# Optimization experiments

Hardware: AMD Instinct MI355X
Metric: run time of the kernel (lower is better)

Reference implementation:

```python
"""Hybrid autoregressive decoder trunk with DEPTH identical layers. Each layer computes
  h = h + RMSNorm_post_mix(Mixer(RMSNorm_pre_mix(h)))
  h = h + RMSNorm_post_ffn(ConvGLU(RMSNorm_pre_ffn(h)))
Mixer: one combined input projection whose columns are split among
  A) sliding-window (128) grouped-query softmax attention with learned per-head sinks and
     partial rotary (first quarter of each head dim, theta 500000), computed in banded 128-blocks;
  B) gated DeltaNet (delta rule with per-head exponential decay), short causal depthwise conv
     on q/k/v, L2-normalised q/k, gated per-head RMSNorm output, chunked form (chunk 64);
  plus two per-channel sigmoid gate vectors (one per branch). Each branch is projected to
  D_MODEL, gated, summed, then passed through one output projection.
ConvGLU: combined up-projection -> causal depthwise conv (width 3) -> SiLU(gate) * up -> down.
Inputs: x (BATCH, SEQ, D_MODEL) f32; positions (BATCH, SEQ) int32; per-layer weights stacked
on a leading DEPTH axis. Output: (BATCH, SEQ, D_MODEL).
"""
import numpy as np
import jax, jax.numpy as jnp
from jax import lax

D_MODEL = 2048
BATCH = 8
SEQ = 4096
DEPTH = 4

ATTN_HEADS = 16
ATTN_KV_HEADS = 4
ATTN_GROUP = ATTN_HEADS // ATTN_KV_HEADS
ATTN_HEAD_DIM = 128
WINDOW = 128
ATTN_BLOCK = 128
ROPE_THETA = 500000.0
ROT_DIM = ATTN_HEAD_DIM // 4
DN_HEADS = 16
DN_KEY_DIM = 128
DN_VALUE_DIM = 128
DN_CONV = 4
DN_CHUNK = 64
D_FF = 11 * D_MODEL // 4
FFN_CONV = 3
EPS = 1e-6

ATTN_Q_W = ATTN_HEADS * ATTN_HEAD_DIM
ATTN_KV_W = ATTN_KV_HEADS * ATTN_HEAD_DIM
DN_K_W = DN_HEADS * DN_KEY_DIM
DN_V_W = DN_HEADS * DN_VALUE_DIM
DN_QKV_W = 2 * DN_K_W + DN_V_W
IN_SPLITS = (ATTN_Q_W, ATTN_KV_W, ATTN_KV_W, DN_QKV_W, DN_HEADS, DN_HEADS, DN_V_W, D_MODEL, D_MODEL)
IN_WIDTH = sum(IN_SPLITS)


def rms_norm(x, w):
    xf = x.astype(jnp.float32)
    y = xf * lax.rsqrt(jnp.mean(xf * xf, axis=-1, keepdims=True) + EPS)
    return (y * w.astype(jnp.float32)).astype(x.dtype)


def l2_norm(x):
    return x * lax.rsqrt(jnp.sum(x * x, axis=-1, keepdims=True) + EPS)


def causal_depthwise_conv(x, w):
    k_width = w.shape[0]
    s = x.shape[1]
    xp = jnp.pad(x, ((0, 0), (k_width - 1, 0), (0, 0)))
    y = xp[:, 0:s] * w[0]
    for j in range(1, k_width):
        y = y + xp[:, j:j + s] * w[j]
    return y


def rope_tables(positions):
    inv_freq = ROPE_THETA ** (-jnp.arange(0, ROT_DIM, 2, dtype=jnp.float32) / ROT_DIM)
    ang = positions.astype(jnp.float32)[..., None] * inv_freq
    return jnp.cos(ang)[:, :, None, :], jnp.sin(ang)[:, :, None, :]


def partial_rope(x, cos, sin):
    half = ROT_DIM // 2
    x1 = x[..., :half].astype(jnp.float32)
    x2 = x[..., half:ROT_DIM].astype(jnp.float32)
    r1 = (x1 * cos - x2 * sin).astype(x.dtype)
    r2 = (x2 * cos + x1 * sin).astype(x.dtype)
    return jnp.concatenate([r1, r2, x[..., ROT_DIM:]], axis=-1)


def sliding_window_attention(q, k, v, sinks):
    b, s = q.shape[0], q.shape[1]
    nb = s // ATTN_BLOCK
    qb = q.reshape(b, nb, ATTN_BLOCK, ATTN_KV_HEADS, ATTN_GROUP, ATTN_HEAD_DIM).transpose(1, 0, 2, 3, 4, 5)

    def band(t):
        tb = t.reshape(b, nb, ATTN_BLOCK, ATTN_KV_HEADS, ATTN_HEAD_DIM)
        prev = jnp.concatenate([jnp.zeros_like(tb[:, :1]), tb[:, :-1]], axis=1)
        return jnp.concatenate([prev, tb], axis=2).transpose(1, 0, 2, 3, 4)

    kb, vb = band(k), band(v)
    r = jnp.arange(ATTN_BLOCK)[:, None]
    c = jnp.arange(2 * ATTN_BLOCK)[None, :]
    dist = r + ATTN_BLOCK - c
    in_band = (dist >= 0) & (dist < WINDOW)
    sink = sinks.astype(jnp.float32).reshape(ATTN_KV_HEADS, ATTN_GROUP)[None, :, :, None, None]
    scale = ATTN_HEAD_DIM ** -0.5

    def one_block(args):
        qi, ki, vi, bi = args
        logits = jnp.einsum('bqkgd,bckd->bkgqc', qi, ki).astype(jnp.float32) * scale
        valid = in_band & ((bi * ATTN_BLOCK - ATTN_BLOCK + c) >= 0)
        logits = jnp.where(valid, logits, -jnp.inf)
        m = jnp.maximum(jnp.max(logits, axis=-1, keepdims=True), sink)
        p = jnp.exp(logits - m)
        denom = jnp.sum(p, axis=-1, keepdims=True) + jnp.exp(sink - m)
        return jnp.einsum('bkgqc,bckd->bqkgd', (p / denom).astype(vi.dtype), vi)

    out = lax.map(one_block, (qb, kb, vb, jnp.arange(nb)))
    return out.transpose(1, 0, 2, 3, 4, 5).reshape(b, s, ATTN_Q_W)


def gated_delta_rule(q, k, v, beta, g):
    b, s, h, _ = q.shape
    nc = s // DN_CHUNK
    q = l2_norm(q) * (DN_KEY_DIM ** -0.5)
    k = l2_norm(k)

    def chunks(t):
        return t.reshape(b, nc, DN_CHUNK, h, t.shape[-1]).transpose(0, 1, 3, 2, 4)

    q, k, v = chunks(q), chunks(k), chunks(v)
    beta = beta.reshape(b, nc, DN_CHUNK, h).transpose(0, 1, 3, 2)
    g = jnp.cumsum(g.reshape(b, nc, DN_CHUNK, h).transpose(0, 1, 3, 2), axis=-1)
    tri = jnp.tril(jnp.ones((DN_CHUNK, DN_CHUNK), dtype=bool))
    strict = jnp.tril(jnp.ones((DN_CHUNK, DN_CHUNK), dtype=bool), -1)
    decay = jnp.exp(jnp.where(tri, g[..., :, None] - g[..., None, :], -jnp.inf))
    kk = jnp.einsum('bnhid,bnhjd->bnhij', k, k)
    a_mat = jnp.where(strict, beta[..., :, None] * kk * decay, 0.0)
    eye = jnp.eye(DN_CHUNK, dtype=jnp.float32)
    t_inv = lax.linalg.triangular_solve(eye + a_mat, jnp.broadcast_to(eye, a_mat.shape),
                                        left_side=True, lower=True, unit_diagonal=True)
    u = jnp.einsum('bnhij,bnhjd->bnhid', t_inv, v * beta[..., None])
    w = jnp.einsum('bnhij,bnhjd->bnhid', t_inv, k * (beta * jnp.exp(g))[..., None])
    qk = jnp.where(tri, jnp.einsum('bnhid,bnhjd->bnhij', q, k) * decay, 0.0)

    def step(state, inp):
        qc, kc, uc, wc, gc, qkc = inp
        v_new = uc - jnp.einsum('bhcd,bhde->bhce', wc, state)
        o = (jnp.einsum('bhcd,bhde->bhce', qc * jnp.exp(gc)[..., None], state)
             + jnp.einsum('bhij,bhje->bhie', qkc, v_new))
        g_last = gc[..., -1]
        state = (state * jnp.exp(g_last)[..., None, None]
                 + jnp.einsum('bhcd,bhce->bhde', kc * jnp.exp(g_last[..., None] - gc)[..., None], v_new))
        return state, o

    xs = tuple(jnp.moveaxis(t, 1, 0) for t in (q, k, u, w, g, qk))
    state0 = jnp.zeros((b, h, DN_KEY_DIM, DN_VALUE_DIM), jnp.float32)
    _, o = lax.scan(step, state0, xs)
    return o.transpose(1, 0, 3, 2, 4).reshape(b, s, h, DN_VALUE_DIM)


def hybrid_mixer(xn, cos, sin, w_in, sinks, dn_conv_w, dn_a_log, dn_dt_bias, dn_norm_w,
                 w_branch_attn, w_branch_dn, w_out):
    b, s, _ = xn.shape
    proj = xn @ w_in
    idx = np.cumsum(IN_SPLITS)[:-1].tolist()
    q_a, k_a, v_a, qkv_d, b_d, a_d, z_d, g_a, g_d = jnp.split(proj, idx, axis=-1)

    q_a = partial_rope(q_a.reshape(b, s, ATTN_HEADS, ATTN_HEAD_DIM), cos, sin)
    k_a = partial_rope(k_a.reshape(b, s, ATTN_KV_HEADS, ATTN_HEAD_DIM), cos, sin)
    v_a = v_a.reshape(b, s, ATTN_KV_HEADS, ATTN_HEAD_DIM)
    o_a = sliding_window_attention(q_a, k_a, v_a, sinks)

    qkv_d = jax.nn.silu(causal_depthwise_conv(qkv_d, dn_conv_w)).astype(jnp.float32)
    q_d, k_d, v_d = jnp.split(qkv_d, [DN_K_W, 2 * DN_K_W], axis=-1)
    beta = jax.nn.sigmoid(b_d.astype(jnp.float32))
    g = -jnp.exp(dn_a_log.astype(jnp.float32)) * jax.nn.softplus(b_d.dtype.type(1) * a_d.astype(jnp.float32) + dn_dt_bias.astype(jnp.float32))
    o_d = gated_delta_rule(q_d.reshape(b, s, DN_HEADS, DN_KEY_DIM), k_d.reshape(b, s, DN_HEADS, DN_KEY_DIM),
                           v_d.reshape(b, s, DN_HEADS, DN_VALUE_DIM), beta, g)
    z = z_d.reshape(b, s, DN_HEADS, DN_VALUE_DIM).astype(jnp.float32)
    o_d = (o_d * lax.rsqrt(jnp.mean(o_d * o_d, axis=-1, keepdims=True) + EPS)
           * dn_norm_w.astype(jnp.float32) * jax.nn.silu(z))
    o_d = o_d.reshape(b, s, DN_V_W).astype(xn.dtype)

    y = jax.nn.sigmoid(g_a) * (o_a @ w_branch_attn) + jax.nn.sigmoid(g_d) * (o_d @ w_branch_dn)
    return y @ w_out


def conv_glu_ffn(xn, w_up, conv_w, conv_b, w_down):
    u = causal_depthwise_conv(xn @ w_up, conv_w) + conv_b
    gate, val = jnp.split(u, 2, axis=-1)
    return (jax.nn.silu(gate) * val) @ w_down


def setup_inputs(seed: int = 0) -> dict:
    key = jax.random.key(seed)
    ks = jax.random.split(key, 20)
    f32 = jnp.float32
    L, D = DEPTH, D_MODEL

    def normal(k, shape, scale):
        return jax.random.normal(k, shape, f32) * scale

    def gain(k, shape):
        return 1.0 + 0.02 * jax.random.normal(k, shape, f32)

    x = normal(ks[0], (BATCH, SEQ, D), 1.0)
    positions = (jax.random.randint(ks[1], (BATCH, 1), 0, 4096, dtype=jnp.int32)
                 + jnp.arange(SEQ, dtype=jnp.int32)[None, :])
    dt = jnp.exp(jax.random.uniform(ks[7], (L, DN_HEADS), f32, np.log(1e-3), np.log(1e-1)))
    return {
        "x": x,
        "positions": positions,
        "norm_mix_pre": gain(ks[2], (L, D)),
        "w_in": normal(ks[3], (L, D, IN_WIDTH), D ** -0.5),
        "attn_sinks": normal(ks[4], (L, ATTN_HEADS), 1.0),
        "dn_conv_w": normal(ks[5], (L, DN_CONV, DN_QKV_W), DN_CONV ** -0.5),
        "dn_a_log": jnp.log(jax.random.uniform(ks[6], (L, DN_HEADS), f32, 1.0, 16.0)),
        "dn_dt_bias": dt + jnp.log(-jnp.expm1(-dt)),
        "dn_norm_w": gain(ks[8], (L, DN_VALUE_DIM)),
        "w_branch_attn": normal(ks[9], (L, ATTN_Q_W, D), ATTN_Q_W ** -0.5),
        "w_branch_dn": normal(ks[10], (L, DN_V_W, D), DN_V_W ** -0.5),
        "w_out": normal(ks[11], (L, D, D), D ** -0.5),
        "norm_mix_post": gain(ks[12], (L, D)),
        "norm_ffn_pre": gain(ks[13], (L, D)),
        "w_ffn_up": normal(ks[14], (L, D, 2 * D_FF), D ** -0.5),
        "ffn_conv_w": normal(ks[15], (L, FFN_CONV, 2 * D_FF), FFN_CONV ** -0.5),
        "ffn_conv_b": normal(ks[16], (L, 2 * D_FF), 0.01),
        "w_ffn_down": normal(ks[17], (L, D_FF, D), D_FF ** -0.5),
        "norm_ffn_post": gain(ks[18], (L, D)),
    }


def reference(x, positions, norm_mix_pre, w_in, attn_sinks, dn_conv_w, dn_a_log, dn_dt_bias, dn_norm_w,
              w_branch_attn, w_branch_dn, w_out, norm_mix_post, norm_ffn_pre, w_ffn_up, ffn_conv_w,
              ffn_conv_b, w_ffn_down, norm_ffn_post):
    cos, sin = rope_tables(positions)
    h = x
    for l in range(DEPTH):
        xn = rms_norm(h, norm_mix_pre[l])
        mix = hybrid_mixer(xn, cos, sin, w_in[l], attn_sinks[l], dn_conv_w[l], dn_a_log[l], dn_dt_bias[l],
                           dn_norm_w[l], w_branch_attn[l], w_branch_dn[l], w_out[l])
        h = h + rms_norm(mix, norm_mix_post[l])
        xf = rms_norm(h, norm_ffn_pre[l])
        f = conv_glu_ffn(xf, w_ffn_up[l], ffn_conv_w[l], ffn_conv_b[l], w_ffn_down[l])
        h = h + rms_norm(f, norm_ffn_post[l])
    return h
```

## Files before the change

kernel.hip:

```cpp
#include <hip/hip_runtime.h>
#include <cstdio>
#include <cstdint>

#ifndef MK_ONE_LAUNCH
#define MK_ONE_LAUNCH 1
#endif

typedef __bf16 bf16x2n_t __attribute__((ext_vector_type(2)));
typedef float f32x2n_t __attribute__((ext_vector_type(2)));
__device__ __forceinline__ unsigned pk2(float lo, float hi) { f32x2n_t v = {lo, hi}; return __builtin_bit_cast(unsigned, __builtin_convertvector(v, bf16x2n_t)); }
__device__ __forceinline__ float bf_lo(unsigned w) { return __uint_as_float(w << 16); }
__device__ __forceinline__ float bf_hi(unsigned w) { return __uint_as_float(w & 0xffff0000u); }
__device__ __forceinline__ float bf1(unsigned short h) { return __uint_as_float(((unsigned)h) << 16); }
__device__ __forceinline__ float sigmoidf_(float x) { return 1.0f / (1.0f + __expf(-x)); }
__device__ __forceinline__ float siluf_(float x) { return x / (1.0f + __expf(-x)); }

namespace pg8 {
#define PG8_LAS __attribute__((address_space(3)))
typedef unsigned short bf16_t;
typedef short bf16x8 __attribute__((ext_vector_type(8)));
typedef float f32x4 __attribute__((ext_vector_type(4)));
typedef unsigned u32x4 __attribute__((ext_vector_type(4)));
constexpr int BM = 256, BK = 64, HALF = 128, HTB = HALF * BK * 2  , STAGE_BYTES = 8 * HTB, NXCD = 8, WGM = 8;

__host__ __device__ __forceinline__ int lds_byte(int r, int c) { const int st = (r >> 4) * 2 + (c >> 5), rr = r & 15, cc = c & 31, ob = rr * 64 + cc * 2; return st * 1024 + (ob ^ (((ob >> 9) & 1) << 5)); }
__host__ __device__ __forceinline__ void stage_rc(int b, int& R, int& C) { const int st = b / 1024, sb = b % 1024, swz = sb ^ (((sb >> 9) & 1) << 5); R = (st >> 1) * 16 + swz / 64; C = (st & 1) * 32 + (swz % 64) / 2; }
__host__ __device__ __forceinline__ int perm32(int rho) { const int n = rho >> 4, i = rho & 15; return 8 * (i >> 2) + 4 * n + (i & 3); }

struct Unit { int pm, pn; };
struct Gemm { const bf16_t* A; const bf16_t* Bt; int M, N, K; };

struct StaticOrder {
    int nM, nN, nwg, G, c;
    __host__ __device__ void init(int M, int N, int G_, int c_) { nM = M / BM; nN = N / BM; nwg = nM * nN; G = G_; c = c_; }
    __host__ __device__ bool next(int i, Unit& u) const {
        const long L = (long)i * G + c; if (L >= nwg) return false;
        int wgid = (int)L; { const int q = nwg / NXCD, r = nwg % NXCD, xcd = wgid % NXCD, off = wgid / NXCD; wgid = (xcd < r ? xcd * (q + 1) : r * (q + 1) + (xcd - r) * q) + off; }
        const int nig = WGM * nN, gid = wgid / nig, fm = gid * WGM, gsz = (nM - fm) < WGM ? (nM - fm) : WGM;
        u.pm = fm + ((wgid % nig) % gsz); u.pn = (wgid % nig) / gsz; return true;
    }
    __device__ __forceinline__ void a_ready(const Unit&) const {}
    __device__ __forceinline__ void done(const Unit&) const {}
};

__device__ __forceinline__ u32x4 pack8v(const f32x4 v0, const f32x4 v1) { u32x4 w; w.x = pk2(v0[0], v0[1]); w.y = pk2(v0[2], v0[3]); w.z = pk2(v1[0], v1[1]); w.w = pk2(v1[2], v1[3]); return w; }
__device__ __forceinline__ void unpack8v(const u32x4 w, f32x4& v0, f32x4& v1) { v0[0] = bf_lo(w.x); v0[1] = bf_hi(w.x); v0[2] = bf_lo(w.y); v0[3] = bf_hi(w.y); v1[0] = bf_lo(w.z); v1[1] = bf_hi(w.z); v1[2] = bf_lo(w.w); v1[3] = bf_hi(w.w); }

struct EpiPlain {
    static constexpr bool PERM = true, AFTER_DRAIN = false;
    bf16_t* O; int ldc;
    __device__ __forceinline__ void operator()(const f32x4 (&acc)[2][2][4][2], const Unit& u, int wr, int wc, int fr, int fq) const {
        const int row0 = u.pm * BM + wr * 64 + fr, col0 = u.pn * BM + wc * 32 + 8 * fq;
#pragma unroll
        for (int ai = 0; ai < 2; ++ai)
#pragma unroll
            for (int m = 0; m < 4; ++m) { bf16_t* rowp = O + (size_t)(row0 + ai * HALF + m * 16) * ldc + col0;
#pragma unroll
                for (int bj = 0; bj < 2; ++bj) *(u32x4*)(rowp + bj * HALF) = pack8v(acc[ai][bj][m][0], acc[ai][bj][m][1]); }
    }
};

struct EpiInProj {
    static constexpr bool PERM = true, AFTER_DRAIN = false;
    bf16_t *QA, *KA, *VA, *QKVD, *ZD, *GA, *GD; float* BAf; const float* rope;
    __device__ __forceinline__ void operator()(const f32x4 (&acc)[2][2][4][2], const Unit& u, int wr, int wc, int fr, int fq) const {
        const int pn = u.pn; const int row0 = u.pm * BM + wr * 64 + fr;
        if (pn == 60) {
            if (wc == 0) {
#pragma unroll
                for (int ai = 0; ai < 2; ++ai)
#pragma unroll
                    for (int m = 0; m < 4; ++m) { float* p = BAf + (size_t)(row0 + ai * HALF + m * 16) * 32 + 8 * fq; *(f32x4*)p = acc[ai][0][m][0]; *(f32x4*)(p + 4) = acc[ai][0][m][1]; }
            }
            return;
        }
        bf16_t* base; int ldc, colt; bool rope_on = false;
        if (pn < 8) { base = QA; ldc = 2048; colt = pn * 256; rope_on = true; }
        else if (pn < 10) { base = KA; ldc = 512; colt = (pn - 8) * 256; rope_on = true; }
        else if (pn < 12) { base = VA; ldc = 512; colt = (pn - 10) * 256; }
        else if (pn < 36) { base = QKVD; ldc = 6144; colt = (pn - 12) * 256; }
        else if (pn < 44) { base = ZD; ldc = 2048; colt = (pn - 36) * 256; }
        else if (pn < 52) { base = GA; ldc = 2048; colt = (pn - 44) * 256; }
        else { base = GD; ldc = 2048; colt = (pn - 52) * 256; }
        const int col0 = colt + wc * 32 + 8 * fq;
        const bool do_rope = rope_on && (wc == 0);
        const float sg = (fq < 2) ? -1.f : 1.f;
#pragma unroll
        for (int ai = 0; ai < 2; ++ai)
#pragma unroll
            for (int m = 0; m < 4; ++m) { const int row = row0 + ai * HALF + m * 16; bf16_t* rowp = base + (size_t)row * ldc + col0;
                f32x4 c0 = {1.f, 1.f, 1.f, 1.f}, c1 = c0, s0 = {0.f, 0.f, 0.f, 0.f}, s1 = s0;
                if (do_rope) { const float* rp = rope + (size_t)row * 32 + 8 * (fq & 1); c0 = *(const f32x4*)rp; c1 = *(const f32x4*)(rp + 4); s0 = *(const f32x4*)(rp + 16); s1 = *(const f32x4*)(rp + 20); }
#pragma unroll
                for (int bj = 0; bj < 2; ++bj) { f32x4 v0 = acc[ai][bj][m][0], v1 = acc[ai][bj][m][1];
                    if (do_rope) { f32x4 p0, p1;
#pragma unroll
                        for (int e = 0; e < 4; ++e) { p0[e] = __shfl_xor(v0[e], 32); p1[e] = __shfl_xor(v1[e], 32); }
                        v0 = v0 * c0 + sg * (p0 * s0); v1 = v1 * c1 + sg * (p1 * s1); }
                    *(u32x4*)(rowp + bj * HALF) = pack8v(v0, v1); } }
    }
};

template <int MODE> struct EpiGate {
    static constexpr bool PERM = true, AFTER_DRAIN = false;
    bf16_t* Y; const bf16_t* G;
    __device__ __forceinline__ void operator()(const f32x4 (&acc)[2][2][4][2], const Unit& u, int wr, int wc, int fr, int fq) const {
        const int row0 = u.pm * BM + wr * 64 + fr, col0 = u.pn * BM + wc * 32 + 8 * fq;
#pragma unroll
        for (int ai = 0; ai < 2; ++ai)
#pragma unroll
            for (int m = 0; m < 4; ++m) { const size_t off = (size_t)(row0 + ai * HALF + m * 16) * 2048 + col0;
#pragma unroll
                for (int bj = 0; bj < 2; ++bj) { f32x4 g0, g1; unpack8v(*(const u32x4*)(G + off + bj * HALF), g0, g1);
                    f32x4 v0 = acc[ai][bj][m][0], v1 = acc[ai][bj][m][1];
#pragma unroll
                    for (int e = 0; e < 4; ++e) { v0[e] *= sigmoidf_(g0[e]); v1[e] *= sigmoidf_(g1[e]); }
                    if (MODE == 1) { f32x4 y0, y1; unpack8v(*(const u32x4*)(Y + off + bj * HALF), y0, y1); v0 += y0; v1 += y1; }
                    *(u32x4*)(Y + off + bj * HALF) = pack8v(v0, v1); } }
    }
};

template <class Epi, class Sched, bool ALIGN_EPI = false, bool SP2 = false>
__device__ __forceinline__ void gemm_phase(PG8_LAS unsigned char* lds, const Gemm g, const Sched& S, const Epi& E) {
    int tid_ = threadIdx.x; asm volatile("" : "+v"(tid_));
    const int tid = tid_, wid = __builtin_amdgcn_readfirstlane(tid >> 6), lane = tid & 63, wr = wid >> 2, wc = wid & 3, fr = lane & 15, fq = lane >> 4;
    const int K = g.K, nt = K / BK;
    unsigned voffA[2], voffB[2];
#pragma unroll
    for (int i = 0; i < 2; ++i) { int R, C; stage_rc(tid * 16 + i * 8192, R, C); const int Rb = Epi::PERM ? ((R & ~31) + perm32(R & 31)) : R;
        voffA[i] = (unsigned)(R * K + C) * 2u; voffB[i] = (unsigned)(Rb * K + C) * 2u; }
    const size_t kstep = (size_t)(BK * 2);
    const size_t hstep = (size_t)HALF * K * 2;
    const size_t tstep = 2 * hstep;
    const unsigned ldsw = (unsigned)wid * 1024u;
    const int aoff = lds_byte(wr * 64 + fr, fq * 8), boff = lds_byte(wc * 32 + fr, fq * 8);
#define PG8_SA(b, h) (((b) * 2 + (h)) * HTB)
#define PG8_SB(b, h) ((4 + (b) * 2 + (h)) * HTB)
#define PG8_STAGE(bufoff, gbase, voff) do { _Pragma("unroll") for (int _i = 0; _i < 2; ++_i) \
        __builtin_amdgcn_global_load_lds((const unsigned*)((const char*)(gbase) + (voff)[_i]), (PG8_LAS unsigned*)(lds + (bufoff) + ldsw + _i * 8192), 16, 0, 0); } while (0)
#define PG8_LDA(dst, b, h) do { _Pragma("unroll") for (int m = 0; m < 4; ++m) _Pragma("unroll") for (int k = 0; k < 2; ++k) dst[m][k] = *(const PG8_LAS bf16x8*)(lds + PG8_SA(b, h) + aoff + m * 2048 + k * 1024); } while (0)
#define PG8_LDB(dst, b, h) do { _Pragma("unroll") for (int n = 0; n < 2; ++n) _Pragma("unroll") for (int k = 0; k < 2; ++k) dst[n][k] = *(const PG8_LAS bf16x8*)(lds + PG8_SB(b, h) + boff + n * 2048 + k * 1024); } while (0)
#define PG8_MMA(ai, bj, At, Bt) do { __builtin_amdgcn_s_setprio(1); _Pragma("unroll") for (int m = 0; m < 4; ++m) _Pragma("unroll") for (int n = 0; n < 2; ++n) _Pragma("unroll") for (int k = 0; k < 2; ++k) \
        acc[ai][bj][m][n] = __builtin_amdgcn_mfma_f32_16x16x32_bf16(Bt[n][k], At[m][k], acc[ai][bj][m][n], 0, 0, 0); __builtin_amdgcn_s_setprio(0); } while (0)
#define PG8_WAIT_V(n) asm volatile("s_waitcnt vmcnt(" #n ")" ::: "memory")
#define PG8_WAIT_L(n) asm volatile("s_waitcnt lgkmcnt(" #n ")" ::: "memory")
#define PG8_BAR __builtin_amdgcn_s_barrier()
#define PG8_SCHED __builtin_amdgcn_sched_barrier(0)
    Unit cur, nxt; int ui = 0;
    if (!S.next(0, cur)) return;
    f32x4 acc[2][2][4][2];
#pragma unroll
    for (int a = 0; a < 2; ++a)
#pragma unroll
        for (int b = 0; b < 2; ++b)
#pragma unroll
            for (int m = 0; m < 4; ++m)
#pragma unroll
                for (int n = 0; n < 2; ++n) acc[a][b][m][n] = (f32x4){0.f, 0.f, 0.f, 0.f};
    bf16x8 At[4][2], B0[2][2], B1[2][2];
    const char* cA = (const char*)g.A + (size_t)cur.pm * tstep; const char* cB = (const char*)g.Bt + (size_t)cur.pn * tstep;
    S.a_ready(cur);
    if constexpr (SP2) {
        PG8_STAGE(PG8_SB(0, 0), cB, voffB); PG8_STAGE(PG8_SB(0, 1), cB + hstep, voffB); PG8_STAGE(PG8_SA(0, 0), cA, voffA); PG8_STAGE(PG8_SA(0, 1), cA + hstep, voffA);
        if (wr == 1) PG8_BAR;
        PG8_WAIT_V(2); PG8_BAR;
        PG8_STAGE(PG8_SB(1, 0), cB + kstep, voffB); PG8_STAGE(PG8_SA(1, 0), cA + kstep, voffA); PG8_STAGE(PG8_SB(1, 1), cB + hstep + kstep, voffB);
        PG8_WAIT_V(6); PG8_BAR;
    } else {
        PG8_STAGE(PG8_SB(0, 0), cB, voffB); PG8_STAGE(PG8_SA(0, 0), cA, voffA); PG8_STAGE(PG8_SB(0, 1), cB + hstep, voffB); PG8_STAGE(PG8_SA(0, 1), cA + hstep, voffA);
        if (wr == 1) PG8_BAR;
        PG8_WAIT_V(4); PG8_BAR;
        PG8_STAGE(PG8_SB(1, 0), cB + kstep, voffB); PG8_STAGE(PG8_SA(1, 0), cA + kstep, voffA); PG8_STAGE(PG8_SB(1, 1), cB + hstep + kstep, voffB);
        PG8_WAIT_V(6); PG8_BAR;
    }
    for (;;) {
        const bool has_next = S.next(ui + 1, nxt);
        const char* nA = has_next ? (const char*)g.A + (size_t)nxt.pm * tstep : cA; const char* nB = has_next ? (const char*)g.Bt + (size_t)nxt.pn * tstep : cB;
        for (int t = 0; t < nt; t += 2) {
            const bool last = (t == nt - 2);
            const char* a1 = cA + (size_t)(t + 1) * kstep;
            const char* a2 = last ? nA : cA + (size_t)(t + 2) * kstep; const char* b2 = last ? nB : cB + (size_t)(t + 2) * kstep;
            const char* a3 = a2 + kstep; const char* b3 = b2 + kstep;
            if (last && has_next) S.a_ready(nxt);
            if constexpr (SP2) {
            PG8_LDB(B0, 0, 0); PG8_LDB(B1, 0, 1); PG8_SCHED; PG8_LDA(At, 0, 0); PG8_STAGE(PG8_SA(1, 1), a1 + hstep, voffA);
            PG8_WAIT_V(8); PG8_WAIT_L(0); PG8_BAR; PG8_MMA(0, 0, At, B0); PG8_MMA(0, 1, At, B1); PG8_BAR; PG8_SCHED;
            PG8_LDA(At, 0, 1); PG8_STAGE(PG8_SB(0, 0), b2, voffB); PG8_STAGE(PG8_SB(0, 1), b2 + hstep, voffB); PG8_STAGE(PG8_SA(0, 0), a2, voffA);
            PG8_WAIT_V(8); PG8_WAIT_L(0); PG8_BAR; PG8_MMA(1, 0, At, B0); PG8_MMA(1, 1, At, B1); PG8_BAR; PG8_SCHED;
            PG8_LDB(B0, 1, 0); PG8_LDB(B1, 1, 1); PG8_SCHED; PG8_LDA(At, 1, 0); PG8_STAGE(PG8_SA(0, 1), a2 + hstep, voffA);
            PG8_WAIT_V(8); PG8_WAIT_L(0); PG8_BAR; PG8_MMA(0, 0, At, B0); PG8_MMA(0, 1, At, B1); PG8_BAR; PG8_SCHED;
            PG8_LDA(At, 1, 1); PG8_STAGE(PG8_SB(1, 0), b3, voffB); PG8_STAGE(PG8_SB(1, 1), b3 + hstep, voffB); PG8_STAGE(PG8_SA(1, 0), a3, voffA);
            PG8_WAIT_V(8); PG8_WAIT_L(0); PG8_BAR; PG8_MMA(1, 0, At, B0); PG8_MMA(1, 1, At, B1); PG8_BAR; PG8_SCHED;
            } else {
            PG8_LDB(B0, 0, 0); PG8_SCHED; PG8_LDA(At, 0, 0); PG8_STAGE(PG8_SA(1, 1), a1 + hstep, voffA);
            PG8_WAIT_L(8); PG8_BAR; PG8_WAIT_L(0); PG8_MMA(0, 0, At, B0); PG8_BAR; PG8_SCHED;
            PG8_LDB(B1, 0, 1); PG8_STAGE(PG8_SB(0, 0), b2, voffB);
            PG8_BAR; PG8_WAIT_L(0); PG8_MMA(0, 1, At, B1); PG8_BAR;
            PG8_LDA(At, 0, 1); PG8_STAGE(PG8_SA(0, 0), a2, voffA);
            PG8_BAR; PG8_WAIT_L(0); PG8_MMA(1, 0, At, B0); PG8_BAR; PG8_SCHED;
            PG8_STAGE(PG8_SB(0, 1), b2 + hstep, voffB);
            PG8_WAIT_V(6); PG8_BAR; PG8_MMA(1, 1, At, B1); PG8_BAR;
            PG8_LDB(B0, 1, 0); PG8_SCHED; PG8_LDA(At, 1, 0); PG8_STAGE(PG8_SA(0, 1), a2 + hstep, voffA);
            PG8_WAIT_L(8); PG8_BAR; PG8_WAIT_L(0); PG8_MMA(0, 0, At, B0); PG8_BAR; PG8_SCHED;
            PG8_LDB(B1, 1, 1); PG8_STAGE(PG8_SB(1, 0), b3, voffB);
            PG8_BAR; PG8_WAIT_L(0); PG8_MMA(0, 1, At, B1); PG8_BAR;
            PG8_LDA(At, 1, 1); PG8_STAGE(PG8_SA(1, 0), a3, voffA);
            PG8_BAR; PG8_WAIT_L(0); PG8_MMA(1, 0, At, B0); PG8_BAR; PG8_SCHED;
            PG8_STAGE(PG8_SB(1, 1), b3 + hstep, voffB);
            PG8_WAIT_V(6); PG8_BAR; PG8_MMA(1, 1, At, B1); PG8_BAR;
            }
        }
        if constexpr (ALIGN_EPI) { if (wr == 0) PG8_BAR; }
        if constexpr (!Epi::AFTER_DRAIN) { E(acc, cur, wr, wc, fr, fq); S.done(cur); }
        if (!has_next) break;
#pragma unroll
        for (int a = 0; a < 2; ++a)
#pragma unroll
            for (int b = 0; b < 2; ++b)
#pragma unroll
                for (int m = 0; m < 4; ++m)
#pragma unroll
                    for (int n = 0; n < 2; ++n) acc[a][b][m][n] = (f32x4){0.f, 0.f, 0.f, 0.f};
        cur = nxt; cA = nA; cB = nB; ++ui;
        if constexpr (ALIGN_EPI) { if (wr == 1) PG8_BAR; }
    }
    PG8_WAIT_V(0);
    if constexpr (!ALIGN_EPI) { if (wr == 0) PG8_BAR; }
    PG8_BAR;
    if constexpr (Epi::AFTER_DRAIN) { E.fused(acc, cur, wr, wc, fr, fq, lds, wid, lane); S.done(cur); }
#undef PG8_SA
#undef PG8_SB
#undef PG8_STAGE
#undef PG8_LDA
#undef PG8_LDB
#undef PG8_MMA
#undef PG8_WAIT_V
#undef PG8_WAIT_L
#undef PG8_BAR
#undef PG8_SCHED
}
}

#define LAS __attribute__((address_space(3)))
typedef unsigned short bf16_t;
typedef float f32x4 __attribute__((ext_vector_type(4)));
typedef unsigned u32x4 __attribute__((ext_vector_type(4)));
typedef unsigned u32x2 __attribute__((ext_vector_type(2)));
constexpr int NB = 8, SEQ = 4096, T = NB * SEQ, D = 2048, DEPTH = 4;
constexpr int NIN_ORIG = 15392, NIN = 15616, DFF = 5632, NUP = 2 * DFF;
constexpr int NWAVES = 8, NTHREADS = 512;
constexpr float EPS = 1e-6f;
constexpr int NPH = 12;
constexpr int NPHASES = DEPTH * NPH;

constexpr size_t MiB = 1ull << 20;
constexpr size_t WS_CTL = 0, CTL_ZERO_BYTES = 1 * MiB;
constexpr size_t WS_ROPE = 1 * MiB;
constexpr size_t WS_BA = 5 * MiB;
constexpr size_t WT_IN = 16 * MiB, WT_BA = 77 * MiB, WT_BD = 85 * MiB, WT_OUT = 93 * MiB, WT_UP = 101 * MiB, WT_DOWN = 145 * MiB;
constexpr size_t WS_XN = 168 * MiB;
constexpr size_t WS_QA = 296 * MiB;
constexpr size_t WS_KA = 424 * MiB, WS_VA = 456 * MiB;
constexpr size_t WS_QKVD = 488 * MiB;
constexpr size_t WS_ZD = 872 * MiB;
constexpr size_t WS_GA = 1000 * MiB, WS_GD = 1128 * MiB;
constexpr size_t WS_DN = 1256 * MiB;
constexpr size_t WS_END = 1834 * MiB;
constexpr int CW_BAR = 4096;
constexpr int CW_QUEUE = 16384;

constexpr int LDS_BYTES = 163840;
constexpr int MISC_OFF = 163840 - 256;

#define VM_WAIT() asm volatile("s_waitcnt vmcnt(0)" ::: "memory")

#define XB_TMO      128
#define XB_XCNT(j)  (256  + 64 * (j))
#define XB_XSUB(j)  (1280 + 64 * (j))
#define XB_XGEN(j)  (2304 + 64 * (j))
#define XB_TOP      3328
#define XB_TOPGEN   3392
#define XCD_BAR_WORDS 3456
#define XB_SPIN_CAP (1u << 22)

__device__ __forceinline__ unsigned xb_ld(unsigned* p)              { return __hip_atomic_load(p, __ATOMIC_RELAXED, __HIP_MEMORY_SCOPE_AGENT); }
__device__ __forceinline__ unsigned xb_add(unsigned* p, unsigned v) { return __hip_atomic_fetch_add(p, v, __ATOMIC_RELAXED, __HIP_MEMORY_SCOPE_AGENT); }
__device__ __forceinline__ unsigned xb_xcc_id() { return (unsigned)__builtin_amdgcn_s_getreg((3 << 11) | 20) & 0xFu; }
#define XB_SPIN(cond, bar) do { unsigned _sp = 0; while (cond) { __builtin_amdgcn_s_sleep(1); \
    if ((++_sp & 255u) == 0u) { if (xb_ld(&(bar)[XB_TMO])) break; if (_sp > XB_SPIN_CAP) { atomicAdd(&(bar)[XB_TMO], 1u); break; } } } } while (0)

struct XcdBarrier {
    unsigned* bar; unsigned x;
    volatile LAS unsigned* st;
};
__device__ __forceinline__ XcdBarrier xcd_barrier_post(unsigned* bar, volatile LAS unsigned* st) {
    XcdBarrier b; b.bar = bar; b.x = xb_xcc_id(); b.st = st;
    if (threadIdx.x == 0) (void)xb_add(&bar[XB_XCNT(b.x)], 1u);
    return b;
}
__device__ __forceinline__ void xcd_barrier_complete(unsigned* bar, unsigned x, unsigned& nloc, unsigned& nx) {
    const unsigned G = gridDim.x * gridDim.y * gridDim.z;
    unsigned sum, cnt, mine, sp = 0u;
    for (;;) {
        sum = 0u; cnt = 0u; mine = 0u;
#pragma unroll
        for (unsigned j = 0; j < 16; ++j) { const unsigned c = xb_ld(&bar[XB_XCNT(j)]); sum += c; cnt += (c > 0u) ? 1u : 0u; mine = (j == x) ? c : mine; }
        if (sum == G) break;
        __builtin_amdgcn_s_sleep(1);
        if ((++sp & 255u) == 0u) { if (xb_ld(&bar[XB_TMO])) break; if (sp > XB_SPIN_CAP) { atomicAdd(&bar[XB_TMO], 1u); break; } }
    }
    nloc = mine > 0u ? mine : 1u; nx = cnt > 0u ? cnt : 1u;
}
__device__ __forceinline__ void xcd_barrier(const XcdBarrier& b) {
    asm volatile("s_waitcnt vmcnt(0)" ::: "memory");
    __syncthreads();
    if (threadIdx.x == 0) {
        unsigned* bar = b.bar;
        __builtin_amdgcn_s_waitcnt(0);
        unsigned nloc = b.st[0], nx = b.st[1];
        if (nloc == 0u) { xcd_barrier_complete(bar, b.x, nloc, nx); b.st[0] = nloc; b.st[1] = nx; }
        const unsigned old = xb_add(&bar[XB_XSUB(b.x)], 1u);
        const unsigned gen = old / nloc;
        if (old + 1u == (gen + 1u) * nloc) {
            __builtin_amdgcn_fence(__ATOMIC_RELEASE, "agent");
            asm volatile("s_waitcnt vmcnt(0)" ::: "memory");
            const unsigned og = xb_add(&bar[XB_TOP], 1u);
            const unsigned tg = og / nx;
            if (og + 1u == (tg + 1u) * nx) xb_add(&bar[XB_TOPGEN], 1u);
            else XB_SPIN(xb_ld(&bar[XB_TOPGEN]) == tg, bar);
            __builtin_amdgcn_fence(__ATOMIC_ACQUIRE, "agent");
            xb_add(&bar[XB_XGEN(b.x)], 1u);
            asm volatile("s_waitcnt vmcnt(0)" ::: "memory");
        } else {
            XB_SPIN(xb_ld(&bar[XB_XGEN(b.x)]) == gen, bar);
            __builtin_amdgcn_fence(__ATOMIC_ACQUIRE, "agent");
            asm volatile("s_waitcnt vmcnt(0)" ::: "memory");
        }
    }
    __syncthreads();
}

struct Args { const void* in[19]; float* out; unsigned char* ws; int ph_lo, ph_hi; };
struct Frame {
    LAS unsigned char* lds;
    int tid, lane, wave;
    unsigned char* ws;
    const float* x; const int* pos; float* out;
};

__device__ __forceinline__ float wave_sum(float v) {
#pragma unroll
    for (int o = 1; o < 64; o <<= 1) v += __shfl_xor(v, o);
    return v;
}
__device__ __forceinline__ float wave_max(float v) {
#pragma unroll
    for (int o = 1; o < 64; o <<= 1) v = fmaxf(v, __shfl_xor(v, o));
    return v;
}

__device__ __forceinline__ void transpose_item(const float* W, int K, int N, bf16_t* WT, LAS float* scr, int item, int lane, bool remap) {
    const int nblk = N / 32, kb = item / nblk, nb = item % nblk, k0 = 64 * kb, n0 = 32 * nb;
    int n0d = n0;
    if (remap) n0d = (n0 < 9216) ? n0 : ((n0 == 9216) ? 15360 : n0 - 32);
#pragma unroll 8
    for (int i = 0; i < 32; ++i) { const int kk = 2 * i + (lane >> 5); scr[kk * 33 + (lane & 31)] = W[(size_t)(k0 + kk) * N + n0 + (lane & 31)]; }
    asm volatile("s_waitcnt lgkmcnt(0)" ::: "memory");
    const int c = lane & 7;
#pragma unroll
    for (int j = 0; j < 4; ++j) { const int n = (lane >> 3) + 8 * j; const LAS float* s = scr + (8 * c) * 33 + n;
        u32x4 o; o.x = pk2(s[0 * 33], s[1 * 33]); o.y = pk2(s[2 * 33], s[3 * 33]); o.z = pk2(s[4 * 33], s[5 * 33]); o.w = pk2(s[6 * 33], s[7 * 33]);
        *(u32x4*)(WT + (size_t)(n0d + n) * K + k0 + 8 * c) = o; }
    asm volatile("s_waitcnt lgkmcnt(0)" ::: "memory");
}
__device__ __forceinline__ void ph_convert_weights(Frame& F, const Args& a, int l) {
    LAS float* scr = (LAS float*)(F.lds + F.wave * 8448);
    const int gw = blockIdx.x * NWAVES + F.wave, NGW = gridDim.x * NWAVES;
    constexpr int I_IN = (D / 64) * (NIN_ORIG / 32), I_SQ = (D / 64) * (D / 32), I_UP = (D / 64) * (NUP / 32), I_DN = (DFF / 64) * (D / 32);
    constexpr int NITEMS = I_IN + 3 * I_SQ + I_UP + I_DN;
    const float* w_in = (const float*)a.in[3] + (size_t)l * D * NIN_ORIG;
    const float* w_ba = (const float*)a.in[9] + (size_t)l * D * D;
    const float* w_bd = (const float*)a.in[10] + (size_t)l * D * D;
    const float* w_out = (const float*)a.in[11] + (size_t)l * D * D;
    const float* w_up = (const float*)a.in[14] + (size_t)l * D * NUP;
    const float* w_dn = (const float*)a.in[17] + (size_t)l * DFF * D;
    for (int it = gw; it < NITEMS; it += NGW) {
        int r = it;
        if (r < I_IN) { transpose_item(w_in, D, NIN_ORIG, (bf16_t*)(F.ws + WT_IN), scr, r, F.lane, true); continue; } r -= I_IN;
        if (r < I_SQ) { transpose_item(w_ba, D, D, (bf16_t*)(F.ws + WT_BA), scr, r, F.lane, false); continue; } r -= I_SQ;
        if (r < I_SQ) { transpose_item(w_bd, D, D, (bf16_t*)(F.ws + WT_BD), scr, r, F.lane, false); continue; } r -= I_SQ;
        if (r < I_SQ) { transpose_item(w_out, D, D, (bf16_t*)(F.ws + WT_OUT), scr, r, F.lane, false); continue; } r -= I_SQ;
        if (r < I_UP) { transpose_item(w_up, D, NUP, (bf16_t*)(F.ws + WT_UP), scr, r, F.lane, false); continue; } r -= I_UP;
        transpose_item(w_dn, DFF, D, (bf16_t*)(F.ws + WT_DOWN), scr, r, F.lane, false);
    }
    { u32x4* z = (u32x4*)(F.ws + WT_IN + (size_t)NIN_ORIG * D * 2); const int n16 = (NIN - NIN_ORIG) * D * 2 / 16;
      for (int i = blockIdx.x * NTHREADS + F.tid; i < n16; i += gridDim.x * NTHREADS) z[i] = (u32x4){0u, 0u, 0u, 0u}; }
}

__device__ const float INV_FREQ[16] = {1.000000000e+00f, 4.403665960e-01f, 1.939227432e-01f, 8.539710194e-02f, 3.760603070e-02f, 1.656043902e-02f, 7.292664610e-03f, 3.211445874e-03f,
                                       1.414213562e-03f, 6.227723788e-04f, 2.742481884e-04f, 1.207697351e-04f, 5.318296098e-05f, 2.341999971e-05f, 1.031338616e-05f, 4.541670478e-06f};
__device__ __forceinline__ void ph_rope_table(Frame& F) {
    float* rope = (float*)(F.ws + WS_ROPE);
    for (int idx = blockIdx.x * NTHREADS + F.tid; idx < T * 16; idx += gridDim.x * NTHREADS) {
        const int t = idx >> 4, i = idx & 15;
        const float angf = (float)F.pos[t] * INV_FREQ[i];
        const double ang = (double)angf;
        const double TWO_PI = 6.283185307179586476925;
        const double r = ang - rint(ang / TWO_PI) * TWO_PI;
        const double r2 = r * r;
        double c = 1.0, s = r, tc = 1.0, ts = r;
#pragma unroll
        for (int k = 1; k <= 14; ++k) { tc *= -r2 / (double)((2 * k - 1) * (2 * k)); c += tc; ts *= -r2 / (double)((2 * k) * (2 * k + 1)); s += ts; }
        rope[(size_t)t * 32 + i] = (float)c; rope[(size_t)t * 32 + 16 + i] = (float)s;
    }
}

__device__ __forceinline__ void ph_norm_first(Frame& F, const float* x, const float* w, bf16_t* xn) {
    const int gw = blockIdx.x * NWAVES + F.wave, NGW = gridDim.x * NWAVES;
    for (int row = gw; row < T; row += NGW) {
        const float* xr = x + (size_t)row * D + 8 * F.lane;
        f32x4 v[4][2]; float ss = 0.f;
#pragma unroll
        for (int j = 0; j < 4; ++j) { v[j][0] = *(const f32x4*)(xr + 512 * j); v[j][1] = *(const f32x4*)(xr + 512 * j + 4);
#pragma unroll
            for (int e = 0; e < 4; ++e) ss += v[j][0][e] * v[j][0][e] + v[j][1][e] * v[j][1][e]; }
        const float rstd = 1.0f / sqrtf(wave_sum(ss) * (1.0f / D) + EPS);
#pragma unroll
        for (int j = 0; j < 4; ++j) { const f32x4 w0 = *(const f32x4*)(w + 512 * j + 8 * F.lane), w1 = *(const f32x4*)(w + 512 * j + 8 * F.lane + 4);
            const f32x4 a0 = v[j][0] * rstd * w0, a1 = v[j][1] * rstd * w1;
            u32x4 o; o.x = pk2(a0[0], a0[1]); o.y = pk2(a0[2], a0[3]); o.z = pk2(a1[0], a1[1]); o.w = pk2(a1[2], a1[3]);
            *(u32x4*)(xn + (size_t)row * D + 512 * j + 8 * F.lane) = o; }
    }
}
__device__ __forceinline__ void ph_norm_res(Frame& F, const bf16_t* src, const float* w1, const float* base, float* out, const float* w2, bf16_t* xn) {
    const int gw = blockIdx.x * NWAVES + F.wave, NGW = gridDim.x * NWAVES;
    for (int row = gw; row < T; row += NGW) {
        const size_t ro = (size_t)row * D + 8 * F.lane;
        f32x4 v[4][2]; float ss = 0.f;
#pragma unroll
        for (int j = 0; j < 4; ++j) { const u32x4 s = *(const u32x4*)(src + ro + 512 * j);
            v[j][0][0] = bf_lo(s.x); v[j][0][1] = bf_hi(s.x); v[j][0][2] = bf_lo(s.y); v[j][0][3] = bf_hi(s.y);
            v[j][1][0] = bf_lo(s.z); v[j][1][1] = bf_hi(s.z); v[j][1][2] = bf_lo(s.w); v[j][1][3] = bf_hi(s.w);
#pragma unroll
            for (int e = 0; e < 4; ++e) ss += v[j][0][e] * v[j][0][e] + v[j][1][e] * v[j][1][e]; }
        const float rstd = 1.0f / sqrtf(wave_sum(ss) * (1.0f / D) + EPS);
        float ss2 = 0.f;
#pragma unroll
        for (int j = 0; j < 4; ++j) { const f32x4 w0 = *(const f32x4*)(w1 + 512 * j + 8 * F.lane), w1v = *(const f32x4*)(w1 + 512 * j + 8 * F.lane + 4);
            const f32x4 b0 = *(const f32x4*)(base + ro + 512 * j), b1 = *(const f32x4*)(base + ro + 512 * j + 4);
            v[j][0] = b0 + v[j][0] * rstd * w0; v[j][1] = b1 + v[j][1] * rstd * w1v;
            *(f32x4*)(out + ro + 512 * j) = v[j][0]; *(f32x4*)(out + ro + 512 * j + 4) = v[j][1];
#pragma unroll
            for (int e = 0; e < 4; ++e) ss2 += v[j][0][e] * v[j][0][e] + v[j][1][e] * v[j][1][e]; }
        if (w2) {
            const float rstd2 = 1.0f / sqrtf(wave_sum(ss2) * (1.0f / D) + EPS);
#pragma unroll
            for (int j = 0; j < 4; ++j) { const f32x4 w0 = *(const f32x4*)(w2 + 512 * j + 8 * F.lane), w1v = *(const f32x4*)(w2 + 512 * j + 8 * F.lane + 4);
                const f32x4 a0 = v[j][0] * rstd2 * w0, a1 = v[j][1] * rstd2 * w1v;
                u32x4 o; o.x = pk2(a0[0], a0[1]); o.y = pk2(a0[2], a0[3]); o.z = pk2(a1[0], a1[1]); o.w = pk2(a1[2], a1[3]);
                *(u32x4*)(xn + ro + 512 * j) = o; }
        }
    }
}

__device__ __forceinline__ void ph_ffn_act(Frame& F, const bf16_t* U, const float* cw, const float* cb, bf16_t* ACT) {
    constexpr int NCI = DFF / 512;
    const int cg = F.tid & 63, rs = F.tid >> 6;
    for (int it = blockIdx.x; it < (T / 64) * NCI; it += gridDim.x) {
        const int ri = it / NCI, ci = it % NCI;
        const int r0 = ri * 64 + rs * 8, ch = ci * 512 + cg * 8;
        const int tl = r0 & (SEQ - 1);
        float wg[3][8], wv[3][8], bg[8], bv[8];
#pragma unroll
        for (int j = 0; j < 3; ++j) { const f32x4 a0 = *(const f32x4*)(cw + (size_t)j * NUP + ch), a1 = *(const f32x4*)(cw + (size_t)j * NUP + ch + 4), c0 = *(const f32x4*)(cw + (size_t)j * NUP + DFF + ch), c1 = *(const f32x4*)(cw + (size_t)j * NUP + DFF + ch + 4);
#pragma unroll
            for (int e = 0; e < 4; ++e) { wg[j][e] = a0[e]; wg[j][4 + e] = a1[e]; wv[j][e] = c0[e]; wv[j][4 + e] = c1[e]; } }
        { const f32x4 a0 = *(const f32x4*)(cb + ch), a1 = *(const f32x4*)(cb + ch + 4), c0 = *(const f32x4*)(cb + DFF + ch), c1 = *(const f32x4*)(cb + DFF + ch + 4);
#pragma unroll
          for (int e = 0; e < 4; ++e) { bg[e] = a0[e]; bg[4 + e] = a1[e]; bv[e] = c0[e]; bv[4 + e] = c1[e]; } }
        float g0[8], g1[8], v0[8], v1[8];
#pragma unroll
        for (int e = 0; e < 8; ++e) { g0[e] = g1[e] = v0[e] = v1[e] = 0.f; }
        if (tl >= 2) { u32x4 a = *(const u32x4*)(U + (size_t)(r0 - 2) * NUP + ch), b = *(const u32x4*)(U + (size_t)(r0 - 2) * NUP + DFF + ch);
            g0[0] = bf_lo(a.x); g0[1] = bf_hi(a.x); g0[2] = bf_lo(a.y); g0[3] = bf_hi(a.y); g0[4] = bf_lo(a.z); g0[5] = bf_hi(a.z); g0[6] = bf_lo(a.w); g0[7] = bf_hi(a.w);
            v0[0] = bf_lo(b.x); v0[1] = bf_hi(b.x); v0[2] = bf_lo(b.y); v0[3] = bf_hi(b.y); v0[4] = bf_lo(b.z); v0[5] = bf_hi(b.z); v0[6] = bf_lo(b.w); v0[7] = bf_hi(b.w); }
        if (tl >= 1) { u32x4 a = *(const u32x4*)(U + (size_t)(r0 - 1) * NUP + ch), b = *(const u32x4*)(U + (size_t)(r0 - 1) * NUP + DFF + ch);
            g1[0] = bf_lo(a.x); g1[1] = bf_hi(a.x); g1[2] = bf_lo(a.y); g1[3] = bf_hi(a.y); g1[4] = bf_lo(a.z); g1[5] = bf_hi(a.z); g1[6] = bf_lo(a.w); g1[7] = bf_hi(a.w);
            v1[0] = bf_lo(b.x); v1[1] = bf_hi(b.x); v1[2] = bf_lo(b.y); v1[3] = bf_hi(b.y); v1[4] = bf_lo(b.z); v1[5] = bf_hi(b.z); v1[6] = bf_lo(b.w); v1[7] = bf_hi(b.w); }
#pragma unroll
        for (int r = 0; r < 8; ++r) {
            const u32x4 a = *(const u32x4*)(U + (size_t)(r0 + r) * NUP + ch), b = *(const u32x4*)(U + (size_t)(r0 + r) * NUP + DFF + ch);
            float g2[8], v2[8], o[8];
            g2[0] = bf_lo(a.x); g2[1] = bf_hi(a.x); g2[2] = bf_lo(a.y); g2[3] = bf_hi(a.y); g2[4] = bf_lo(a.z); g2[5] = bf_hi(a.z); g2[6] = bf_lo(a.w); g2[7] = bf_hi(a.w);
            v2[0] = bf_lo(b.x); v2[1] = bf_hi(b.x); v2[2] = bf_lo(b.y); v2[3] = bf_hi(b.y); v2[4] = bf_lo(b.z); v2[5] = bf_hi(b.z); v2[6] = bf_lo(b.w); v2[7] = bf_hi(b.w);
#pragma unroll
            for (int e = 0; e < 8; ++e) { const float g = wg[0][e] * g0[e] + wg[1][e] * g1[e] + wg[2][e] * g2[e] + bg[e]; const float v = wv[0][e] * v0[e] + wv[1][e] * v1[e] + wv[2][e] * v2[e] + bv[e];
                o[e] = siluf_(g) * v; g0[e] = g1[e]; g1[e] = g2[e]; v0[e] = v1[e]; v1[e] = v2[e]; }
            u32x4 w; w.x = pk2(o[0], o[1]); w.y = pk2(o[2], o[3]); w.z = pk2(o[4], o[5]); w.w = pk2(o[6], o[7]);
            *(u32x4*)(ACT + (size_t)(r0 + r) * DFF + ch) = w;
        }
    }
}

__device__ __forceinline__ void ph_attn_naive(Frame& F, bf16_t* QA, const bf16_t* KA, const bf16_t* VA, const float* sinks) {
    const int gw = blockIdx.x * NWAVES + F.wave, NGW = gridDim.x * NWAVES;
    const int lane = F.lane;
    for (int it = gw; it < T * 16; it += NGW) {
        const int row = it >> 4, hd = it & 15, kvh = hd >> 2, tl = row & (SEQ - 1);
        const float sink = sinks[hd];
        float s[2];
#pragma unroll
        for (int half = 0; half < 2; ++half) {
            const int off = 127 - (half * 64 + lane);
            float acc = 0.f;
            if (off <= tl) {
                const bf16_t* kp = KA + (size_t)(row - off) * 512 + kvh * 128; const bf16_t* qp = QA + (size_t)row * 2048 + hd * 128;
#pragma unroll 4
                for (int c = 0; c < 16; ++c) { const u32x4 kk = *(const u32x4*)(kp + 8 * c), qq = *(const u32x4*)(qp + 8 * c);
                    acc += bf_lo(kk.x) * bf_lo(qq.x) + bf_hi(kk.x) * bf_hi(qq.x) + bf_lo(kk.y) * bf_lo(qq.y) + bf_hi(kk.y) * bf_hi(qq.y)
                         + bf_lo(kk.z) * bf_lo(qq.z) + bf_hi(kk.z) * bf_hi(qq.z) + bf_lo(kk.w) * bf_lo(qq.w) + bf_hi(kk.w) * bf_hi(qq.w); }
                s[half] = acc * 0.08838834764831845f;
            } else s[half] = -__builtin_inff();
        }
        const float m = fmaxf(wave_max(fmaxf(s[0], s[1])), sink);
        const float p0 = __expf(s[0] - m), p1 = __expf(s[1] - m);
        const float denom = wave_sum(p0 + p1) + __expf(sink - m);
        float o0 = 0.f, o1 = 0.f;
        for (int j = 0; j < 128; ++j) {
            const float pj = __shfl((j < 64) ? p0 : p1, j & 63);
            const int off = 127 - j;
            if (off <= tl) { const unsigned vv = *(const unsigned*)(VA + (size_t)(row - off) * 512 + kvh * 128 + 2 * lane); o0 += pj * bf_lo(vv); o1 += pj * bf_hi(vv); }
        }
        const float inv = 1.0f / denom;
        asm volatile("" ::: "memory");
        *(unsigned*)(QA + (size_t)row * 2048 + hd * 128 + 2 * lane) = pk2(o0 * inv, o1 * inv);
    }
}

typedef short bf16x8_t __attribute__((ext_vector_type(8)));
typedef short s16x4_t __attribute__((ext_vector_type(4)));
typedef float f32x16_t __attribute__((ext_vector_type(16)));
#define MFMA32(a, b, c) __builtin_amdgcn_mfma_f32_32x32x16_bf16((a), (b), (c), 0, 0, 0)
__device__ __forceinline__ s16x4_t lds_tr16(LAS unsigned char* p) { typedef short v4i16_t __attribute__((ext_vector_type(4))); return __builtin_bit_cast(s16x4_t, __builtin_amdgcn_ds_read_tr16_b64_v4i16((LAS v4i16_t*)p)); }
__device__ __forceinline__ void ph_attn(Frame& F, bf16_t* QA, const bf16_t* KA, const bf16_t* VA, const float* sinks, int first, int stride) {
    LAS unsigned char* Ks = F.lds; LAS unsigned char* Vs = F.lds + 65536;
    const int lane = F.lane, w = F.wave, r = lane & 31, h = lane >> 5;
    const int vlane = ((4 * h + ((lane & 15) >> 2)) * 256) + (16 * ((lane >> 4) & 1) + 4 * (lane & 3)) * 2;
    for (int it = first; it < NB * 32 * 4; it += stride) {
        const int kvh = it & 3, blk = (it >> 2) & 31, b = it >> 7;
        const int t0 = b * SEQ + blk * 128;
        const int tk0 = (blk > 0) ? t0 - 128 : t0;
#pragma unroll
        for (int j = 0; j < 8; ++j) { const int cid = F.tid + 512 * j, key = cid >> 4, c16 = cid & 15;
            const int tok = (key < 128) ? tk0 + key : t0 + key - 128;
            const u32x4 kv = *(const u32x4*)(KA + (size_t)tok * 512 + kvh * 128 + c16 * 8), vv = *(const u32x4*)(VA + (size_t)tok * 512 + kvh * 128 + c16 * 8);
            *(LAS u32x4*)(Ks + key * 256 + ((c16 ^ (key & 15)) << 4)) = kv; *(LAS u32x4*)(Vs + key * 256 + c16 * 16) = vv; }
        __syncthreads();
        const int hd = kvh * 4 + (w >> 1);
        const float sink = sinks[hd];
#pragma unroll 1
        for (int si = 0; si < 2; ++si) {
            const int s = 2 * (w & 1) + si;
            bf16_t* qrow = QA + (size_t)(t0 + 32 * s + r) * 2048 + hd * 128;
            bf16x8_t qf[8];
#pragma unroll
            for (int ks = 0; ks < 8; ++ks) qf[ks] = *(const bf16x8_t*)(qrow + 16 * ks + 8 * h);
            f32x16_t S[5];
#pragma unroll
            for (int ct = 0; ct < 5; ++ct) { f32x16_t acc;
#pragma unroll
                for (int i = 0; i < 16; ++i) acc[i] = 0.f;
                const int key = 32 * (s + ct) + r;
#pragma unroll
                for (int ks = 0; ks < 8; ++ks) { const bf16x8_t kf = *(const LAS bf16x8_t*)(Ks + key * 256 + (((2 * ks + h) ^ (key & 15)) << 4)); acc = MFMA32(kf, qf[ks], acc); }
                S[ct] = acc; }
            const int qi = 32 * s + r;
            float mx = -__builtin_inff();
#pragma unroll
            for (int ct = 0; ct < 5; ++ct)
#pragma unroll
                for (int i = 0; i < 16; ++i) { const int c = 32 * (s + ct) + (i & 3) + 8 * (i >> 2) + 4 * h;
                    const bool valid = (c > qi) && (c <= qi + 128) && (blk > 0 || c >= 128);
                    const float v = valid ? S[ct][i] * 0.08838834764831845f : -__builtin_inff(); S[ct][i] = v; mx = fmaxf(mx, v); }
            mx = fmaxf(mx, __shfl_xor(mx, 32));
            const float m = fmaxf(mx, sink);
            float sum = 0.f;
#pragma unroll
            for (int ct = 0; ct < 5; ++ct)
#pragma unroll
                for (int i = 0; i < 16; ++i) { const float p = __expf(S[ct][i] - m); S[ct][i] = p; sum += p; }
            sum += __shfl_xor(sum, 32);
            const float inv = 1.0f / (sum + __expf(sink - m));
            f32x16_t O[4];
#pragma unroll
            for (int dt = 0; dt < 4; ++dt)
#pragma unroll
                for (int i = 0; i < 16; ++i) O[dt][i] = 0.f;
#pragma unroll
            for (int ct = 0; ct < 5; ++ct)
#pragma unroll
                for (int s2 = 0; s2 < 2; ++s2) {
                    u32x4 pw; pw.x = pk2(S[ct][8 * s2 + 0], S[ct][8 * s2 + 1]); pw.y = pk2(S[ct][8 * s2 + 2], S[ct][8 * s2 + 3]); pw.z = pk2(S[ct][8 * s2 + 4], S[ct][8 * s2 + 5]); pw.w = pk2(S[ct][8 * s2 + 6], S[ct][8 * s2 + 7]);
                    const bf16x8_t pf = __builtin_bit_cast(bf16x8_t, pw);
                    LAS unsigned char* vb = Vs + vlane + (32 * (s + ct) + 16 * s2) * 256;
#pragma unroll
                    for (int dt = 0; dt < 4; ++dt) { const s16x4_t va = lds_tr16(vb + dt * 64), vc = lds_tr16(vb + dt * 64 + 2048);
                        const bf16x8_t vf = __builtin_shufflevector(va, vc, 0, 1, 2, 3, 4, 5, 6, 7);
                        O[dt] = MFMA32(vf, pf, O[dt]); }
                }
#pragma unroll
            for (int dt = 0; dt < 4; ++dt)
#pragma unroll
                for (int gq = 0; gq < 4; ++gq) { u32x2 o; o.x = pk2(O[dt][4 * gq] * inv, O[dt][4 * gq + 1] * inv); o.y = pk2(O[dt][4 * gq + 2] * inv, O[dt][4 * gq + 3] * inv);
                    *(u32x2*)(qrow + 32 * dt + 8 * gq + 4 * h) = o; }
        }
        __syncthreads();
    }
}

constexpr int DR_W = 0, DR_QG = 16384, DR_KG = 32768, DR_QK = 49152, DR_DL = 57344, DR_U = 57600, DR_BYTES = 73984;
constexpr int DN_LBUF = 58368;
#define MFMA16(a, b, c) __builtin_amdgcn_mfma_f32_16x16x32_bf16((a), (b), (c), 0, 0, 0)
__device__ __forceinline__ int tsw(int row, int col) { return row * 272 + col * 2; }
__device__ __forceinline__ bf16_t bf16r(float v) { return (bf16_t)(pk2(v, 0.f) & 0xffffu); }
__device__ __forceinline__ void unpack8(const u32x4 w, float* o) { o[0] = bf_lo(w.x); o[1] = bf_hi(w.x); o[2] = bf_lo(w.y); o[3] = bf_hi(w.y); o[4] = bf_lo(w.z); o[5] = bf_hi(w.z); o[6] = bf_lo(w.w); o[7] = bf_hi(w.w); }
__device__ __forceinline__ bf16x8_t packstep(const f32x16_t& X, const int s) { u32x4 p; p.x = pk2(X[8 * s], X[8 * s + 1]); p.y = pk2(X[8 * s + 2], X[8 * s + 3]); p.z = pk2(X[8 * s + 4], X[8 * s + 5]); p.w = pk2(X[8 * s + 6], X[8 * s + 7]); return __builtin_bit_cast(bf16x8_t, p); }

__device__ __forceinline__ void ph_dn_prep(Frame& F, const bf16_t* QKVD, const float* BAf, const float* convw, const float* a_log, const float* dt_bias, unsigned char* DN) {
    const int hb = F.tid >> 8, ltid = F.tid & 255, lw = (F.tid >> 6) & 3, lane = F.lane;
    LAS unsigned char* HB = F.lds + hb * 77824;
    LAS unsigned char* QH = HB; LAS unsigned char* KH = HB + 17408; LAS unsigned char* VH = HB + 34816;
    LAS float* AT = (LAS float*)(HB + 52224);
    LAS unsigned char* QKS = HB + 68608;
    LAS float* SC = (LAS float*)(HB + 76800);
    for (int it = blockIdx.x; it < NB * 64 * 8; it += gridDim.x) {
        const int hp = it & 7, cidx = it >> 3, h = 2 * hp + hb, b = cidx >> 6, n = cidx & 63;
        const int tb = cidx * 64;
        unsigned char* rec = DN + (size_t)((b * 16 + h) * 64 + n) * DR_BYTES;
        { const int cg = ltid & 15, rs = ltid >> 4;
#pragma unroll 1
          for (int sec = 0; sec < 3; ++sec) {
              const int col = sec * 2048 + h * 128 + 8 * cg;
              u32x4 xr[7];
#pragma unroll
              for (int k = 0; k < 7; ++k) { const int rloc = 4 * rs - 3 + k;
                  if (n * 64 + rloc >= 0) xr[k] = *(const u32x4*)(QKVD + (size_t)(tb + rloc) * 6144 + col); else xr[k] = (u32x4){0u, 0u, 0u, 0u}; }
              float wv[4][8];
#pragma unroll
              for (int j = 0; j < 4; ++j) { const f32x4 a0 = *(const f32x4*)(convw + j * 6144 + col), a1 = *(const f32x4*)(convw + j * 6144 + col + 4);
#pragma unroll
                  for (int e = 0; e < 4; ++e) { wv[j][e] = a0[e]; wv[j][4 + e] = a1[e]; } }
              LAS unsigned char* tile = (sec == 0) ? QH : ((sec == 1) ? KH : VH);
#pragma unroll
              for (int rr = 0; rr < 4; ++rr) { float o[8]; float ss = 0.f; float x0[8], x1[8], x2[8], x3[8]; unpack8(xr[rr], x0); unpack8(xr[rr + 1], x1); unpack8(xr[rr + 2], x2); unpack8(xr[rr + 3], x3);
#pragma unroll
                  for (int e = 0; e < 8; ++e) { const float a = wv[0][e] * x0[e] + wv[1][e] * x1[e] + wv[2][e] * x2[e] + wv[3][e] * x3[e]; o[e] = siluf_(a); ss += o[e] * o[e]; }
                  if (sec < 2) { ss += __shfl_xor(ss, 1); ss += __shfl_xor(ss, 2); ss += __shfl_xor(ss, 4); ss += __shfl_xor(ss, 8);
                      const float sc = (1.0f / sqrtf(ss + 1e-6f)) * ((sec == 0) ? 0.08838834764831845f : 1.0f);
#pragma unroll
                      for (int e = 0; e < 8; ++e) o[e] *= sc; }
                  u32x4 pw; pw.x = pk2(o[0], o[1]); pw.y = pk2(o[2], o[3]); pw.z = pk2(o[4], o[5]); pw.w = pk2(o[6], o[7]);
                  *(LAS u32x4*)(tile + tsw(4 * rs + rr, 8 * cg)) = pw; }
          } }
        if (lw == 0) { const int i = lane; const size_t tok = (size_t)tb + i;
            const float bd = BAf[tok * 32 + h], ad = BAf[tok * 32 + 16 + h];
            const float xs = ad + dt_bias[h]; const float sp = (xs > 20.f) ? xs : log1pf(__expf(xs));
            float gc = -__expf(a_log[h]) * sp;
#pragma unroll
            for (int o = 1; o < 64; o <<= 1) { const float t = __shfl_up(gc, o); if (lane >= o) gc += t; }
            const float gl = __shfl(gc, 63);
            SC[i] = sigmoidf_(bd); SC[64 + i] = gc; SC[128 + i] = __expf(gc); SC[192 + i] = __expf(gl - gc);
            if (lane == 0) *(float*)(rec + DR_DL) = __expf(gl); }
        __syncthreads();
        { const int I = lw, fr = lane & 15, fq = lane >> 4;
          bf16x8_t ak[4], aq[4];
#pragma unroll
          for (int ks = 0; ks < 4; ++ks) { ak[ks] = *(const LAS bf16x8_t*)(KH + tsw(16 * I + fr, 32 * ks + 8 * fq)); aq[ks] = *(const LAS bf16x8_t*)(QH + tsw(16 * I + fr, 32 * ks + 8 * fq)); }
          float gci[4], bti[4];
#pragma unroll
          for (int q = 0; q < 4; ++q) { gci[q] = SC[64 + 16 * I + 4 * fq + q]; bti[q] = SC[16 * I + 4 * fq + q]; }
#pragma unroll
          for (int J = 0; J < 4; ++J) { f32x4 ckk = {0.f, 0.f, 0.f, 0.f}, cqk = ckk;
#pragma unroll
              for (int ks = 0; ks < 4; ++ks) { const bf16x8_t bfr = *(const LAS bf16x8_t*)(KH + tsw(16 * J + fr, 32 * ks + 8 * fq)); ckk = MFMA16(ak[ks], bfr, ckk); cqk = MFMA16(aq[ks], bfr, cqk); }
              const int j = 16 * J + fr; const float gcj = SC[64 + j];
              f32x4 av;
#pragma unroll
              for (int q = 0; q < 4; ++q) { const int i = 16 * I + 4 * fq + q; const float ex = __expf(fminf(gci[q] - gcj, 0.f));
                  av[q] = (j < i) ? bti[q] * ckk[q] * ex : 0.f;
                  *(LAS bf16_t*)(QKS + (i * 64 + j) * 2) = bf16r((j <= i) ? cqk[q] * ex : 0.f); }
              *(LAS f32x4*)(AT + j * 64 + 16 * I + 4 * fq) = av; } }
        __syncthreads();
#pragma unroll
        for (int q4 = 0; q4 < 4; ++q4) { const int p = ltid + 256 * q4, mk = p >> 6, lp = p & 63, hh = lp >> 5, rr = lp & 31, mt = mk >> 3, ks = mk & 7, row = 32 * mt + rr;
            const u32x2 a = *(const LAS u32x2*)(QH + tsw(row, 16 * ks + 4 * hh)), b2 = *(const LAS u32x2*)(QH + tsw(row, 16 * ks + 8 + 4 * hh));
            const float sc = SC[128 + row];
            u32x4 o; o.x = pk2(bf_lo(a.x) * sc, bf_hi(a.x) * sc); o.y = pk2(bf_lo(a.y) * sc, bf_hi(a.y) * sc); o.z = pk2(bf_lo(b2.x) * sc, bf_hi(b2.x) * sc); o.w = pk2(bf_lo(b2.y) * sc, bf_hi(b2.y) * sc);
            *(u32x4*)(rec + DR_QG + p * 16) = o; }
#pragma unroll
        for (int q4 = 0; q4 < 4; ++q4) { const int p = ltid + 256 * q4, mk = p >> 6, lp = p & 63, hh = lp >> 5, rr = lp & 31, mt = mk >> 2, ks = mk & 3, d = 32 * mt + rr;
            float v[8];
#pragma unroll
            for (int j = 0; j < 8; ++j) { const int cc = 16 * ks + 8 * (j >> 2) + 4 * hh + (j & 3); v[j] = bf1(*(const LAS bf16_t*)(KH + tsw(cc, d))) * SC[192 + cc]; }
            u32x4 o; o.x = pk2(v[0], v[1]); o.y = pk2(v[2], v[3]); o.z = pk2(v[4], v[5]); o.w = pk2(v[6], v[7]);
            *(u32x4*)(rec + DR_KG + p * 16) = o; }
#pragma unroll
        for (int q2 = 0; q2 < 2; ++q2) { const int p = ltid + 256 * q2, mk = p >> 6, lp = p & 63, hh = lp >> 5, rr = lp & 31, mt = mk >> 2, ks = mk & 3, i = 32 * mt + rr;
            const u32x2 a = *(const LAS u32x2*)(QKS + (i * 64 + 16 * ks + 4 * hh) * 2), b2 = *(const LAS u32x2*)(QKS + (i * 64 + 16 * ks + 8 + 4 * hh) * 2);
            u32x4 o; o.x = a.x; o.y = a.y; o.z = b2.x; o.w = b2.y;
            *(u32x4*)(rec + DR_QK + p * 16) = o; }
        float x[64];
        if (ltid < 128) {
#pragma unroll
            for (int i = 0; i < 64; ++i) x[i] = -bf1(*(const LAS bf16_t*)(KH + tsw(i, ltid))) * SC[i] * SC[128 + i];
        } else {
#pragma unroll
            for (int i = 0; i < 64; ++i) x[i] = bf1(*(const LAS bf16_t*)(VH + tsw(i, ltid - 128))) * SC[i];
        }
#ifndef DBG_NO_SOLVE
#pragma unroll
        for (int j = 0; j < 63; ++j) { const float xj = x[j];
#pragma unroll
            for (int b4 = (j + 1) >> 2; b4 < 16; ++b4) { const f32x4 a = *(const LAS f32x4*)(AT + j * 64 + 4 * b4);
#pragma unroll
                for (int q = 0; q < 4; ++q) { if (4 * b4 + q > j) x[4 * b4 + q] -= a[q] * xj; } } }
#endif
        __syncthreads();
        if (ltid < 128) {
#pragma unroll
            for (int i = 0; i < 64; ++i) *(LAS bf16_t*)(QH + tsw(i, ltid)) = bf16r(x[i]);
        } else {
#pragma unroll
            for (int c8 = 0; c8 < 8; ++c8) { u32x4 o; o.x = pk2(x[8 * c8], x[8 * c8 + 1]); o.y = pk2(x[8 * c8 + 2], x[8 * c8 + 3]); o.z = pk2(x[8 * c8 + 4], x[8 * c8 + 5]); o.w = pk2(x[8 * c8 + 6], x[8 * c8 + 7]);
                *(LAS u32x4*)(KH + (ltid - 128) * 128 + c8 * 16) = o; }
        }
        __syncthreads();
#pragma unroll
        for (int q4 = 0; q4 < 4; ++q4) { const int p = ltid + 256 * q4, mk = p >> 6, lp = p & 63, hh = lp >> 5, rr = lp & 31, mt = mk >> 3, ks = mk & 7, row = 32 * mt + rr;
            const u32x2 a = *(const LAS u32x2*)(QH + tsw(row, 16 * ks + 4 * hh)), b2 = *(const LAS u32x2*)(QH + tsw(row, 16 * ks + 8 + 4 * hh));
            u32x4 o; o.x = a.x; o.y = a.y; o.z = b2.x; o.w = b2.y;
            *(u32x4*)(rec + DR_W + p * 16) = o; }
#pragma unroll
        for (int q2 = 0; q2 < 2; ++q2) { const int p = ltid + 256 * q2, mk = p >> 6, lp = p & 63, hh = lp >> 5, rr = lp & 31, ct = mk >> 2, et = mk & 3, e = 32 * et + rr;
            u32x2 g[4];
#pragma unroll
            for (int gq = 0; gq < 4; ++gq) g[gq] = *(const LAS u32x2*)(KH + e * 128 + (32 * ct + 8 * gq + 4 * hh) * 2);
            u32x4 o0, o1; o0.x = g[0].x; o0.y = g[0].y; o0.z = g[1].x; o0.w = g[1].y; o1.x = g[2].x; o1.y = g[2].y; o1.z = g[3].x; o1.w = g[3].y;
            *(u32x4*)(rec + DR_U + p * 32) = o0; *(u32x4*)(rec + DR_U + p * 32 + 16) = o1; }
        __syncthreads();
    }
}

__device__ __forceinline__ void dn_epilogue(Frame& F, LAS unsigned char* Ob, bf16_t* ZD, const float* norm_w, int tok0, int h) {
    const int t2 = F.tid - 256, c = t2 >> 2, cq = t2 & 3;
    f32x4 ov[8]; float ss = 0.f;
#pragma unroll
    for (int k = 0; k < 8; ++k) { ov[k] = *(const LAS f32x4*)(Ob + (c * 128 + 32 * cq + 4 * k) * 4); ss += ov[k][0] * ov[k][0] + ov[k][1] * ov[k][1] + ov[k][2] * ov[k][2] + ov[k][3] * ov[k][3]; }
    ss += __shfl_xor(ss, 1); ss += __shfl_xor(ss, 2);
    const float rstd = 1.0f / sqrtf(ss * (1.0f / 128.f) + EPS);
    bf16_t* zp = ZD + (size_t)(tok0 + c) * 2048 + h * 128 + 32 * cq;
#pragma unroll
    for (int k2 = 0; k2 < 4; ++k2) { float z[8]; unpack8(*(const u32x4*)(zp + 8 * k2), z);
        const f32x4 n0 = *(const f32x4*)(norm_w + 32 * cq + 8 * k2), n1 = *(const f32x4*)(norm_w + 32 * cq + 8 * k2 + 4);
        float y[8];
#pragma unroll
        for (int e = 0; e < 4; ++e) { y[e] = ov[2 * k2][e] * rstd * n0[e] * siluf_(z[e]); y[4 + e] = ov[2 * k2 + 1][e] * rstd * n1[e] * siluf_(z[4 + e]); }
        u32x4 o; o.x = pk2(y[0], y[1]); o.y = pk2(y[2], y[3]); o.z = pk2(y[4], y[5]); o.w = pk2(y[6], y[7]);
        *(u32x4*)(zp + 8 * k2) = o; }
}
__device__ __forceinline__ void ph_dn_scan(Frame& F, int it, bf16_t* ZD, const float* norm_w, const unsigned char* DN) {
    const int b = it >> 4, h = it & 15, lane = F.lane, w = F.wave;
    const unsigned char* recs = DN + (size_t)((b * 16 + h) * 64) * DR_BYTES;
    LAS unsigned char* Ob = F.lds + 2 * DN_LBUF;
    for (int k = w; k < 57; k += 8) __builtin_amdgcn_global_load_lds((const unsigned*)(recs + k * 1024 + lane * 16), (LAS unsigned*)(F.lds + k * 1024), 16, 0, 0);
    f32x16_t S[4];
#pragma unroll
    for (int dt = 0; dt < 4; ++dt)
#pragma unroll
        for (int i = 0; i < 16; ++i) S[dt][i] = 0.f;
    u32x4 ucur[2][2], unext[2][2];
#pragma unroll
    for (int ct = 0; ct < 2; ++ct) { ucur[ct][0] = (u32x4){0u, 0u, 0u, 0u}; ucur[ct][1] = ucur[ct][0]; unext[ct][0] = ucur[ct][0]; unext[ct][1] = ucur[ct][0]; }
    if (w < 4) {
#pragma unroll
        for (int ct = 0; ct < 2; ++ct) { const unsigned char* up = recs + DR_U + ((ct * 4 + w) * 64 + lane) * 32; ucur[ct][0] = *(const u32x4*)up; ucur[ct][1] = *(const u32x4*)(up + 16); } }
    asm volatile("s_waitcnt vmcnt(0)" ::: "memory");
    __syncthreads();
#pragma unroll 1
    for (int n = 0; n < 64; ++n) {
        LAS unsigned char* buf = F.lds + (n & 1) * DN_LBUF;
        if (n + 1 < 64) { const unsigned char* rn = recs + (size_t)(n + 1) * DR_BYTES; LAS unsigned char* nb = F.lds + ((n + 1) & 1) * DN_LBUF;
            for (int k = w; k < 57; k += 8) __builtin_amdgcn_global_load_lds((const unsigned*)(rn + k * 1024 + lane * 16), (LAS unsigned*)(nb + k * 1024), 16, 0, 0);
            if (w < 4) {
#pragma unroll
                for (int ct = 0; ct < 2; ++ct) { const unsigned char* up = rn + DR_U + ((ct * 4 + w) * 64 + lane) * 32; unext[ct][0] = *(const u32x4*)up; unext[ct][1] = *(const u32x4*)(up + 16); } } }
        f32x16_t o[2];
#pragma unroll
        for (int ct = 0; ct < 2; ++ct)
#pragma unroll
            for (int i = 0; i < 16; ++i) o[ct][i] = 0.f;
        if (w < 4) {
            const float dl = *(const LAS float*)(buf + DR_DL);
            bf16x8_t sp[8];
#pragma unroll
            for (int ks = 0; ks < 8; ++ks) sp[ks] = packstep(S[ks >> 1], ks & 1);
            f32x16_t v[2];
#pragma unroll
            for (int ct = 0; ct < 2; ++ct) { float t0[8], t1[8]; unpack8(ucur[ct][0], t0); unpack8(ucur[ct][1], t1);
#pragma unroll
                for (int i = 0; i < 8; ++i) { v[ct][i] = t0[i]; v[ct][8 + i] = t1[i]; } }
#pragma unroll
            for (int ct = 0; ct < 2; ++ct)
#pragma unroll
                for (int ks = 0; ks < 8; ++ks) v[ct] = MFMA32(*(const LAS bf16x8_t*)(buf + DR_W + ((ct * 8 + ks) * 64 + lane) * 16), sp[ks], v[ct]);
#pragma unroll
            for (int ct = 0; ct < 2; ++ct)
#pragma unroll
                for (int ks = 0; ks < 8; ++ks) o[ct] = MFMA32(*(const LAS bf16x8_t*)(buf + DR_QG + ((ct * 8 + ks) * 64 + lane) * 16), sp[ks], o[ct]);
            bf16x8_t vp[4];
#pragma unroll
            for (int k2 = 0; k2 < 4; ++k2) vp[k2] = packstep(v[k2 >> 1], k2 & 1);
#pragma unroll
            for (int ct = 0; ct < 2; ++ct)
#pragma unroll
                for (int k2 = 0; k2 < 4; ++k2) { if (ct == 0 && k2 >= 2) continue;
                    o[ct] = MFMA32(*(const LAS bf16x8_t*)(buf + DR_QK + ((ct * 4 + k2) * 64 + lane) * 16), vp[k2], o[ct]); }
#pragma unroll
            for (int dt = 0; dt < 4; ++dt) {
#pragma unroll
                for (int i = 0; i < 16; ++i) S[dt][i] *= dl;
#pragma unroll
                for (int k2 = 0; k2 < 4; ++k2) S[dt] = MFMA32(*(const LAS bf16x8_t*)(buf + DR_KG + ((dt * 4 + k2) * 64 + lane) * 16), vp[k2], S[dt]); }
        } else if (n > 0) dn_epilogue(F, Ob, ZD, norm_w, b * SEQ + (n - 1) * 64, h);
        asm volatile("s_waitcnt vmcnt(0)" ::: "memory");
        __syncthreads();
        if (w < 4) {
#pragma unroll
            for (int ct = 0; ct < 2; ++ct)
#pragma unroll
                for (int i = 0; i < 16; ++i) *(LAS float*)(Ob + ((32 * ct + (i & 3) + 8 * (i >> 2) + 4 * (lane >> 5)) * 128 + 32 * w + (lane & 31)) * 4) = o[ct][i];
#pragma unroll
            for (int ct = 0; ct < 2; ++ct) { ucur[ct][0] = unext[ct][0]; ucur[ct][1] = unext[ct][1]; }
        }
        __syncthreads();
    }
    if (w >= 4) dn_epilogue(F, Ob, ZD, norm_w, b * SEQ + 63 * 64, h);
    __syncthreads();
}

__device__ __forceinline__ void ph_dn_naive(Frame& F, const bf16_t* QKVD, bf16_t* ZD, const float* BAf, const float* convw  , const float* a_log, const float* dt_bias, const float* norm_w) {
    LAS float* sh = (LAS float*)F.lds;
    const int e = F.tid >> 2, dq = F.tid & 3, w8 = F.wave;
    LAS float* qs = sh; LAS float* ks = qs + 128; LAS float* red = qs + 256;
    for (int it = blockIdx.x; it < NB * 16; it += gridDim.x) {
        const int b = it >> 4, h = it & 15;
        float wq[4], wk[4], wv[4];
#pragma unroll
        for (int j = 0; j < 4; ++j) { wq[j] = convw[j * 6144 + h * 128 + e]; wk[j] = convw[j * 6144 + 2048 + h * 128 + e]; wv[j] = convw[j * 6144 + 4096 + h * 128 + e]; }
        const float A = __expf(a_log[h]), dtb = dt_bias[h], nw = norm_w[e];
        float xq[3] = {0.f, 0.f, 0.f}, xk[3] = {0.f, 0.f, 0.f}, xv[3] = {0.f, 0.f, 0.f};
        float S[32];
#pragma unroll
        for (int d = 0; d < 32; ++d) S[d] = 0.f;
        const bf16_t* pq = QKVD + (size_t)b * SEQ * 6144 + h * 128 + e;
        bf16_t* pz = ZD + (size_t)b * SEQ * 2048 + h * 128 + e;
        const float* pba = BAf + (size_t)b * SEQ * 32 + h;
        for (int t = 0; t < SEQ; ++t) {
            const float nq = bf1(pq[0]), nk = bf1(pq[2048]), nv = bf1(pq[4096]);
            const float cq = siluf_(wq[0] * xq[0] + wq[1] * xq[1] + wq[2] * xq[2] + wq[3] * nq);
            const float ck = siluf_(wk[0] * xk[0] + wk[1] * xk[1] + wk[2] * xk[2] + wk[3] * nk);
            const float cv = siluf_(wv[0] * xv[0] + wv[1] * xv[1] + wv[2] * xv[2] + wv[3] * nv);
            xq[0] = xq[1]; xq[1] = xq[2]; xq[2] = nq; xk[0] = xk[1]; xk[1] = xk[2]; xk[2] = nk; xv[0] = xv[1]; xv[1] = xv[2]; xv[2] = nv;
            const float sq = wave_sum(dq ? 0.f : cq * cq), sk = wave_sum(dq ? 0.f : ck * ck);
            if (F.lane == 0) { red[w8 * 2] = sq; red[w8 * 2 + 1] = sk; }
            __syncthreads();
            float ssq = 0.f, ssk = 0.f;
#pragma unroll
            for (int w = 0; w < 8; ++w) { ssq += red[2 * w]; ssk += red[2 * w + 1]; }
            const float qh = cq * (1.0f / sqrtf(ssq + 1e-6f)) * 0.08838834764831845f, kh = ck * (1.0f / sqrtf(ssk + 1e-6f));
            if (dq == 0) { qs[e] = qh; ks[e] = kh; }
            const float bd = pba[0], ad = pba[16];
            const float beta = sigmoidf_(bd);
            const float xs = ad + dtb; const float sp = (xs > 20.f) ? xs : log1pf(__expf(xs));
            const float decay = __expf(-A * sp);
            __syncthreads();
            float dot = 0.f;
#pragma unroll
            for (int d4 = 0; d4 < 8; ++d4) { const f32x4 k4 = *(const LAS f32x4*)(ks + 32 * dq + 4 * d4);
#pragma unroll
                for (int q = 0; q < 4; ++q) { S[4 * d4 + q] *= decay; dot += k4[q] * S[4 * d4 + q]; } }
            dot += __shfl_xor(dot, 1); dot += __shfl_xor(dot, 2);
            const float delta = beta * (cv - dot);
            float o = 0.f;
#pragma unroll
            for (int d4 = 0; d4 < 8; ++d4) { const f32x4 k4 = *(const LAS f32x4*)(ks + 32 * dq + 4 * d4), q4 = *(const LAS f32x4*)(qs + 32 * dq + 4 * d4);
#pragma unroll
                for (int q = 0; q < 4; ++q) { S[4 * d4 + q] += k4[q] * delta; o += q4[q] * S[4 * d4 + q]; } }
            o += __shfl_xor(o, 1); o += __shfl_xor(o, 2);
            const float so = wave_sum(dq ? 0.f : o * o);
            if (F.lane == 0) red[16 + w8] = so;
            __syncthreads();
            float sso = 0.f;
#pragma unroll
            for (int w = 0; w < 8; ++w) sso += red[16 + w];
            if (dq == 0) {
                const float z = bf1(pz[0]);
                const float y = o * (1.0f / sqrtf(sso * (1.0f / 128.f) + EPS)) * nw * siluf_(z);
                pz[0] = (bf16_t)(pk2(y, y) & 0xffffu);
            }
            pq += 6144; pz += 2048; pba += 32;
            __syncthreads();
        }
    }
}

__global__ void __launch_bounds__(NTHREADS, 2) mk_fwd(Args args) {
    extern __shared__ __attribute__((aligned(16))) unsigned char lds_raw[];
    Frame F;
    F.lds = (LAS unsigned char*)lds_raw;
    F.tid = threadIdx.x; F.lane = F.tid & 63; F.wave = __builtin_amdgcn_readfirstlane(F.tid >> 6);
    F.ws = args.ws; F.x = (const float*)args.in[0]; F.pos = (const int*)args.in[1]; F.out = args.out;
    unsigned* ctl = (unsigned*)(F.ws + WS_CTL);
    volatile LAS unsigned* MISC = (volatile LAS unsigned*)(F.lds + MISC_OFF);
#if MK_ONE_LAUNCH
    if (F.tid < 64) MISC[F.tid] = 0u;
    __syncthreads();
    XcdBarrier bar = xcd_barrier_post(ctl + CW_BAR, MISC);
#define GRID_BAR() xcd_barrier(bar)
#else
#define GRID_BAR() do { } while (0)
#endif
    const int lo = args.ph_lo, hi = args.ph_hi;
    const int G = (int)gridDim.x, bx = (int)blockIdx.x;
    bf16_t* XN = (bf16_t*)(F.ws + WS_XN); bf16_t* QA = (bf16_t*)(F.ws + WS_QA); bf16_t* KA = (bf16_t*)(F.ws + WS_KA); bf16_t* VA = (bf16_t*)(F.ws + WS_VA);
    bf16_t* QKVD = (bf16_t*)(F.ws + WS_QKVD); bf16_t* ZD = (bf16_t*)(F.ws + WS_ZD); bf16_t* GA = (bf16_t*)(F.ws + WS_GA); bf16_t* GD = (bf16_t*)(F.ws + WS_GD);
    float* BAf = (float*)(F.ws + WS_BA); float* ROPE = (float*)(F.ws + WS_ROPE);
    bf16_t* Y = XN; bf16_t* MIX = QKVD; bf16_t* UF = QKVD; bf16_t* ACT = (bf16_t*)(F.ws + WS_DN); bf16_t* FO = QA;

    for (int l = 0; l < DEPTH; ++l) {
        const int pb = l * NPH;
#define IN(p) (lo <= pb + (p) && pb + (p) < hi)
#define REFRAME() do { int t_ = threadIdx.x; asm volatile("" : "+v"(t_)); F.tid = t_; F.lane = t_ & 63; F.wave = __builtin_amdgcn_readfirstlane(t_ >> 6); } while (0)
#define SEAM(p) do { if (pb + (p) + 1 < hi) GRID_BAR(); } while (0)
#ifndef NO_P0
        if (IN(0)) { REFRAME();
            ph_convert_weights(F, args, l);
            if (l == 0) { ph_rope_table(F); ph_norm_first(F, F.x, (const float*)args.in[2], XN); }
            SEAM(0);
        }
#endif
#ifndef NO_P1
        if (IN(1)) { REFRAME();
            pg8::Gemm g{XN, (const bf16_t*)(F.ws + WT_IN), T, NIN, D}; pg8::StaticOrder S; S.init(T, NIN, G, bx);
            pg8::EpiInProj E{QA, KA, VA, QKVD, ZD, GA, GD, BAf, ROPE};
            pg8::gemm_phase<pg8::EpiInProj, pg8::StaticOrder, true, true>(F.lds, g, S, E);
            SEAM(1);
        }
#endif
#ifndef NO_P2
        if (IN(2)) { REFRAME();
#ifdef MK_DN_NAIVE
            ph_dn_naive(F, QKVD, ZD, BAf, (const float*)args.in[5] + (size_t)l * 4 * 6144, (const float*)args.in[6] + l * 16, (const float*)args.in[7] + l * 16, (const float*)args.in[8] + l * 128);
#else
            ph_dn_prep(F, QKVD, BAf, (const float*)args.in[5] + (size_t)l * 4 * 6144, (const float*)args.in[6] + l * 16, (const float*)args.in[7] + l * 16, F.ws + WS_DN);
#endif
            SEAM(2);
        }
#endif
#ifndef NO_P3
        if (IN(3)) { REFRAME();
#ifdef MK_DN_NAIVE
            ph_attn(F, QA, KA, VA, (const float*)args.in[4] + l * 16, bx, G);
#else
            { const int half = G / 2;
              if (bx < half) { for (int it = bx; it < NB * 16; it += half) ph_dn_scan(F, it, ZD, (const float*)args.in[8] + l * 128, F.ws + WS_DN); }
              else ph_attn(F, QA, KA, VA, (const float*)args.in[4] + l * 16, bx - half, G - half); }
#endif
            SEAM(3);
        }
#endif
#ifndef NO_P4
        if (IN(4)) { REFRAME();
            pg8::Gemm g{QA, (const bf16_t*)(F.ws + WT_BA), T, D, D}; pg8::StaticOrder S; S.init(T, D, G, bx);
            pg8::EpiGate<0> E{Y, GA};
            pg8::gemm_phase<pg8::EpiGate<0>, pg8::StaticOrder, true, true>(F.lds, g, S, E);
            SEAM(4);
        }
#endif
#ifndef NO_P5
        if (IN(5)) { REFRAME();
            pg8::Gemm g{ZD, (const bf16_t*)(F.ws + WT_BD), T, D, D}; pg8::StaticOrder S; S.init(T, D, G, bx);
            pg8::EpiGate<1> E{Y, GD};
            pg8::gemm_phase<pg8::EpiGate<1>, pg8::StaticOrder, true, true>(F.lds, g, S, E);
            SEAM(5);
        }
#endif
#ifndef NO_P6
        if (IN(6)) { REFRAME();
            pg8::Gemm g{Y, (const bf16_t*)(F.ws + WT_OUT), T, D, D}; pg8::StaticOrder S; S.init(T, D, G, bx);
            pg8::EpiPlain E{MIX, D};
            pg8::gemm_phase<pg8::EpiPlain, pg8::StaticOrder, true, true>(F.lds, g, S, E);
            SEAM(6);
        }
#endif
#ifndef NO_P7
        if (IN(7)) { REFRAME();
            ph_norm_res(F, MIX, (const float*)args.in[12] + (size_t)l * D, (l == 0) ? F.x : (const float*)F.out, F.out, (const float*)args.in[13] + (size_t)l * D, XN);
            SEAM(7);
        }
#endif
#ifndef NO_P8
        if (IN(8)) { REFRAME();
            pg8::Gemm g{XN, (const bf16_t*)(F.ws + WT_UP), T, NUP, D}; pg8::StaticOrder S; S.init(T, NUP, G, bx);
            pg8::EpiPlain E{UF, NUP};
            pg8::gemm_phase<pg8::EpiPlain, pg8::StaticOrder, true, true>(F.lds, g, S, E);
            SEAM(8);
        }
#endif
#ifndef NO_P9
        if (IN(9)) { REFRAME();
            ph_ffn_act(F, UF, (const float*)args.in[15] + (size_t)l * 3 * NUP, (const float*)args.in[16] + (size_t)l * NUP, ACT);
            SEAM(9);
        }
#endif
#ifndef NO_P10
        if (IN(10)) { REFRAME();
            pg8::Gemm g{ACT, (const bf16_t*)(F.ws + WT_DOWN), T, D, DFF}; pg8::StaticOrder S; S.init(T, D, G, bx);
            pg8::EpiPlain E{FO, D};
            pg8::gemm_phase<pg8::EpiPlain, pg8::StaticOrder, true, true>(F.lds, g, S, E);
            SEAM(10);
        }
#endif
#ifndef NO_P11
        if (IN(11)) { REFRAME();
            ph_norm_res(F, FO, (const float*)args.in[18] + (size_t)l * D, (const float*)F.out, F.out, (l + 1 < DEPTH) ? (const float*)args.in[2] + (size_t)(l + 1) * D : nullptr, XN);
            SEAM(11);
        }
#endif
#undef IN
#undef REFRAME
#undef SEAM
    }
}

extern "C" void kernel_launch(void* const* d_in, const int* in_sizes, int n_in, void* d_out, int out_size, void* d_ws, size_t ws_size, hipStream_t stream) {
    static int grid = 0;
    if (grid == 0) {
        if (n_in != 19 || out_size != T * D || ws_size < WS_END) { fprintf(stderr, "kernel_launch: unexpected problem shape (n_in %d out %d ws %zu)\n", n_in, out_size, ws_size); grid = -1; return; }
        int dev = 0, cus = 0, per_cu = 0;
        if (hipGetDevice(&dev) != hipSuccess || hipDeviceGetAttribute(&cus, hipDeviceAttributeMultiprocessorCount, dev) != hipSuccess) { grid = -1; return; }
        if (hipFuncSetAttribute((const void*)mk_fwd, hipFuncAttributeMaxDynamicSharedMemorySize, LDS_BYTES) != hipSuccess) { fprintf(stderr, "kernel_launch: hipFuncSetAttribute failed\n"); grid = -1; return; }
        if (hipOccupancyMaxActiveBlocksPerMultiprocessor(&per_cu, (const void*)mk_fwd, NTHREADS, LDS_BYTES) != hipSuccess || per_cu < 1) fprintf(stderr, "kernel_launch: occupancy query reports %d\n", per_cu);
        (void)hipGetLastError();
        grid = cus;
    }
    if (grid < 0) return;
    if (hipMemsetAsync((char*)d_ws + WS_CTL, 0, CTL_ZERO_BYTES, stream) != hipSuccess) return;
    Args a{};
    for (int i = 0; i < 19; ++i) a.in[i] = d_in[i];
    a.out = (float*)d_out; a.ws = (unsigned char*)d_ws;
#if MK_ONE_LAUNCH
    a.ph_lo = 0; a.ph_hi = NPHASES;
    hipLaunchKernelGGL(mk_fwd, dim3(grid), dim3(NTHREADS), LDS_BYTES, stream, a);
#else
    for (int p = 0; p < NPHASES; ++p) { a.ph_lo = p; a.ph_hi = p + 1; hipLaunchKernelGGL(mk_fwd, dim3(grid), dim3(NTHREADS), LDS_BYTES, stream, a); }
#endif
}
```

Measured before the change: 23.14 ms.

## Replace DeltaNet triangular solve with blocked MFMA inverse and tidy attention output path

The DeltaNet prep phase drops the per-thread 64-step forward substitution and instead inverts the 16x16 diagonal blocks on one wave, then applies a blocked triangular solve with MFMA, storing the strictly lower A in bf16. Attention now writes its output to a separate buffer instead of overwriting Q. Other changes: raw conv loads are issued earlier and held in registers, a few __syncthreads become explicit LDS barriers, reciprocal and rsqrt intrinsics are used for sigmoid, SiLU and L2 norm, the prefix scan uses bpermute, and kernel args are reloaded through the kernarg pointer. Added repeat loops and probe macros give profiling hooks. The bf16 block inverse lowers the precision of the solve, and the larger register arrays may reduce occupancy.

```diff
diff --git a/kernel.hip b/kernel.hip
--- a/kernel.hip
+++ b/kernel.hip
@@ -12,8 +12,8 @@
 __device__ __forceinline__ float bf_lo(unsigned w) { return __uint_as_float(w << 16); }
 __device__ __forceinline__ float bf_hi(unsigned w) { return __uint_as_float(w & 0xffff0000u); }
 __device__ __forceinline__ float bf1(unsigned short h) { return __uint_as_float(((unsigned)h) << 16); }
-__device__ __forceinline__ float sigmoidf_(float x) { return 1.0f / (1.0f + __expf(-x)); }
-__device__ __forceinline__ float siluf_(float x) { return x / (1.0f + __expf(-x)); }
+__device__ __forceinline__ float sigmoidf_(float x) { return __builtin_amdgcn_rcpf(1.0f + __expf(-x)); }
+__device__ __forceinline__ float siluf_(float x) { return x * __builtin_amdgcn_rcpf(1.0f + __expf(-x)); }
 
 namespace pg8 {
 #define PG8_LAS __attribute__((address_space(3)))
@@ -273,6 +273,7 @@
 constexpr int MISC_OFF = 163840 - 256;
 
 #define VM_WAIT() asm volatile("s_waitcnt vmcnt(0)" ::: "memory")
+#define LDS_BARRIER() do { asm volatile("s_waitcnt lgkmcnt(0)" ::: "memory"); __builtin_amdgcn_s_barrier(); asm volatile("" ::: "memory"); } while (0)
 
 #define XB_TMO      128
 #define XB_XCNT(j)  (256  + 64 * (j))
@@ -373,17 +374,17 @@
         *(u32x4*)(WT + (size_t)(n0d + n) * K + k0 + 8 * c) = o; }
     asm volatile("s_waitcnt lgkmcnt(0)" ::: "memory");
 }
-__device__ __forceinline__ void ph_convert_weights(Frame& F, const Args& a, int l) {
+__device__ __forceinline__ void ph_convert_weights(Frame& F, const __attribute__((address_space(4))) Args* a, int l) {
     LAS float* scr = (LAS float*)(F.lds + F.wave * 8448);
     const int gw = blockIdx.x * NWAVES + F.wave, NGW = gridDim.x * NWAVES;
     constexpr int I_IN = (D / 64) * (NIN_ORIG / 32), I_SQ = (D / 64) * (D / 32), I_UP = (D / 64) * (NUP / 32), I_DN = (DFF / 64) * (D / 32);
     constexpr int NITEMS = I_IN + 3 * I_SQ + I_UP + I_DN;
-    const float* w_in = (const float*)a.in[3] + (size_t)l * D * NIN_ORIG;
-    const float* w_ba = (const float*)a.in[9] + (size_t)l * D * D;
-    const float* w_bd = (const float*)a.in[10] + (size_t)l * D * D;
-    const float* w_out = (const float*)a.in[11] + (size_t)l * D * D;
-    const float* w_up = (const float*)a.in[14] + (size_t)l * D * NUP;
-    const float* w_dn = (const float*)a.in[17] + (size_t)l * DFF * D;
+    const float* w_in = (const float*)a->in[3] + (size_t)l * D * NIN_ORIG;
+    const float* w_ba = (const float*)a->in[9] + (size_t)l * D * D;
+    const float* w_bd = (const float*)a->in[10] + (size_t)l * D * D;
+    const float* w_out = (const float*)a->in[11] + (size_t)l * D * D;
+    const float* w_up = (const float*)a->in[14] + (size_t)l * D * NUP;
+    const float* w_dn = (const float*)a->in[17] + (size_t)l * DFF * D;
     for (int it = gw; it < NITEMS; it += NGW) {
         int r = it;
         if (r < I_IN) { transpose_item(w_in, D, NIN_ORIG, (bf16_t*)(F.ws + WT_IN), scr, r, F.lane, true); continue; } r -= I_IN;
@@ -542,7 +543,7 @@
 typedef float f32x16_t __attribute__((ext_vector_type(16)));
 #define MFMA32(a, b, c) __builtin_amdgcn_mfma_f32_32x32x16_bf16((a), (b), (c), 0, 0, 0)
 __device__ __forceinline__ s16x4_t lds_tr16(LAS unsigned char* p) { typedef short v4i16_t __attribute__((ext_vector_type(4))); return __builtin_bit_cast(s16x4_t, __builtin_amdgcn_ds_read_tr16_b64_v4i16((LAS v4i16_t*)p)); }
-__device__ __forceinline__ void ph_attn(Frame& F, bf16_t* QA, const bf16_t* KA, const bf16_t* VA, const float* sinks, int first, int stride) {
+__device__ __forceinline__ void ph_attn(Frame& F, const bf16_t* QA, bf16_t* OA, const bf16_t* KA, const bf16_t* VA, const float* sinks, int first, int stride) {
     LAS unsigned char* Ks = F.lds; LAS unsigned char* Vs = F.lds + 65536;
     const int lane = F.lane, w = F.wave, r = lane & 31, h = lane >> 5;
     const int vlane = ((4 * h + ((lane & 15) >> 2)) * 256) + (16 * ((lane >> 4) & 1) + 4 * (lane & 3)) * 2;
@@ -555,13 +556,13 @@
             const int tok = (key < 128) ? tk0 + key : t0 + key - 128;
             const u32x4 kv = *(const u32x4*)(KA + (size_t)tok * 512 + kvh * 128 + c16 * 8), vv = *(const u32x4*)(VA + (size_t)tok * 512 + kvh * 128 + c16 * 8);
             *(LAS u32x4*)(Ks + key * 256 + ((c16 ^ (key & 15)) << 4)) = kv; *(LAS u32x4*)(Vs + key * 256 + c16 * 16) = vv; }
-        __syncthreads();
+        LDS_BARRIER();
         const int hd = kvh * 4 + (w >> 1);
         const float sink = sinks[hd];
 #pragma unroll 1
         for (int si = 0; si < 2; ++si) {
             const int s = 2 * (w & 1) + si;
-            bf16_t* qrow = QA + (size_t)(t0 + 32 * s + r) * 2048 + hd * 128;
+            const bf16_t* qrow = QA + (size_t)(t0 + 32 * s + r) * 2048 + hd * 128; bf16_t* orow = OA + (size_t)(t0 + 32 * s + r) * 2048 + hd * 128;
             bf16x8_t qf[8];
 #pragma unroll
             for (int ks = 0; ks < 8; ++ks) qf[ks] = *(const bf16x8_t*)(qrow + 16 * ks + 8 * h);
@@ -612,12 +613,27 @@
             for (int dt = 0; dt < 4; ++dt)
 #pragma unroll
                 for (int gq = 0; gq < 4; ++gq) { u32x2 o; o.x = pk2(O[dt][4 * gq] * inv, O[dt][4 * gq + 1] * inv); o.y = pk2(O[dt][4 * gq + 2] * inv, O[dt][4 * gq + 3] * inv);
-                    *(u32x2*)(qrow + 32 * dt + 8 * gq + 4 * h) = o; }
-        }
-        __syncthreads();
-    }
-}
-
+                    *(u32x2*)(orow + 32 * dt + 8 * gq + 4 * h) = o; }
+        }
+        LDS_BARRIER();
+    }
+}
+
+#ifndef DUP_S1
+#define DUP_S1 1
+#endif
+#ifndef DUP_S2
+#define DUP_S2 1
+#endif
+#ifndef DUP_S3
+#define DUP_S3 1
+#endif
+#ifndef DUP_S5
+#define DUP_S5 1
+#endif
+#ifndef DUP_SOLVE
+#define DUP_SOLVE 0
+#endif
 constexpr int DR_W = 0, DR_QG = 16384, DR_KG = 32768, DR_QK = 49152, DR_DL = 57344, DR_U = 57600, DR_BYTES = 73984;
 constexpr int DN_LBUF = 58368;
 #define MFMA16(a, b, c) __builtin_amdgcn_mfma_f32_16x16x32_bf16((a), (b), (c), 0, 0, 0)
@@ -626,25 +642,34 @@
 __device__ __forceinline__ void unpack8(const u32x4 w, float* o) { o[0] = bf_lo(w.x); o[1] = bf_hi(w.x); o[2] = bf_lo(w.y); o[3] = bf_hi(w.y); o[4] = bf_lo(w.z); o[5] = bf_hi(w.z); o[6] = bf_lo(w.w); o[7] = bf_hi(w.w); }
 __device__ __forceinline__ bf16x8_t packstep(const f32x16_t& X, const int s) { u32x4 p; p.x = pk2(X[8 * s], X[8 * s + 1]); p.y = pk2(X[8 * s + 2], X[8 * s + 3]); p.z = pk2(X[8 * s + 4], X[8 * s + 5]); p.w = pk2(X[8 * s + 6], X[8 * s + 7]); return __builtin_bit_cast(bf16x8_t, p); }
 
+__device__ __forceinline__ bf16x8_t mk_b(const f32x4 p, const f32x4 q) { u32x4 w; w.x = pk2(p[0], p[1]); w.y = pk2(p[2], p[3]); w.z = pk2(q[0], q[1]); w.w = pk2(q[2], q[3]); return __builtin_bit_cast(bf16x8_t, w); }
+__device__ __forceinline__ bf16x8_t mk_a(const u32x2 p, const u32x2 q) { u32x4 w; w.x = p.x; w.y = p.y; w.z = q.x; w.w = q.y; return __builtin_bit_cast(bf16x8_t, w); }
 __device__ __forceinline__ void ph_dn_prep(Frame& F, const bf16_t* QKVD, const float* BAf, const float* convw, const float* a_log, const float* dt_bias, unsigned char* DN) {
-    const int hb = F.tid >> 8, ltid = F.tid & 255, lw = (F.tid >> 6) & 3, lane = F.lane;
-    LAS unsigned char* HB = F.lds + hb * 77824;
+    const int hb = F.tid >> 8, lw = (F.tid >> 6) & 3, lane = F.lane;
+    int ltid = F.tid & 255;
+#define DN_LAUNDER() asm volatile("" : "+v"(ltid))
+    LAS unsigned char* HB = F.lds + hb * 75776;
     LAS unsigned char* QH = HB; LAS unsigned char* KH = HB + 17408; LAS unsigned char* VH = HB + 34816;
-    LAS float* AT = (LAS float*)(HB + 52224);
-    LAS unsigned char* QKS = HB + 68608;
-    LAS float* SC = (LAS float*)(HB + 76800);
+    LAS float* AD = (LAS float*)(HB + 52224);
+    LAS unsigned char* ABF = HB + 56320;
+    LAS unsigned char* QKS = HB + 64512;
+    LAS unsigned char* TIB = HB + 72704;
+    LAS float* SC = (LAS float*)(HB + 74752);
+    u32x4 xr[3][7];
+#define DN_LOADRAW(IT) do { const int hp_ = (IT) & 7, cidx_ = (IT) >> 3, h_ = 2 * hp_ + hb, n_ = cidx_ & 63; const int cg_ = ltid & 15, rs_ = ltid >> 4; \
+        _Pragma("unroll") for (int sec_ = 0; sec_ < 3; ++sec_) { const int col_ = sec_ * 2048 + h_ * 128 + 8 * cg_; \
+            _Pragma("unroll") for (int k_ = 0; k_ < 7; ++k_) { const int rloc_ = 4 * rs_ - 3 + k_; \
+                if (n_ * 64 + rloc_ >= 0) xr[sec_][k_] = *(const u32x4*)(QKVD + (size_t)(cidx_ * 64 + rloc_) * 6144 + col_); else xr[sec_][k_] = (u32x4){0u, 0u, 0u, 0u}; } } } while (0)
     for (int it = blockIdx.x; it < NB * 64 * 8; it += gridDim.x) {
         const int hp = it & 7, cidx = it >> 3, h = 2 * hp + hb, b = cidx >> 6, n = cidx & 63;
         const int tb = cidx * 64;
         unsigned char* rec = DN + (size_t)((b * 16 + h) * 64 + n) * DR_BYTES;
+        DN_LAUNDER();
+        DN_LOADRAW(it);
         { const int cg = ltid & 15, rs = ltid >> 4;
-#pragma unroll 1
+#pragma unroll
           for (int sec = 0; sec < 3; ++sec) {
               const int col = sec * 2048 + h * 128 + 8 * cg;
-              u32x4 xr[7];
-#pragma unroll
-              for (int k = 0; k < 7; ++k) { const int rloc = 4 * rs - 3 + k;
-                  if (n * 64 + rloc >= 0) xr[k] = *(const u32x4*)(QKVD + (size_t)(tb + rloc) * 6144 + col); else xr[k] = (u32x4){0u, 0u, 0u, 0u}; }
               float wv[4][8];
 #pragma unroll
               for (int j = 0; j < 4; ++j) { const f32x4 a0 = *(const f32x4*)(convw + j * 6144 + col), a1 = *(const f32x4*)(convw + j * 6144 + col + 4);
@@ -652,26 +677,28 @@
                   for (int e = 0; e < 4; ++e) { wv[j][e] = a0[e]; wv[j][4 + e] = a1[e]; } }
               LAS unsigned char* tile = (sec == 0) ? QH : ((sec == 1) ? KH : VH);
 #pragma unroll
-              for (int rr = 0; rr < 4; ++rr) { float o[8]; float ss = 0.f; float x0[8], x1[8], x2[8], x3[8]; unpack8(xr[rr], x0); unpack8(xr[rr + 1], x1); unpack8(xr[rr + 2], x2); unpack8(xr[rr + 3], x3);
+              for (int rr = 0; rr < 4; ++rr) { float o[8]; float ss = 0.f; float x0[8], x1[8], x2[8], x3[8]; unpack8(xr[sec][rr], x0); unpack8(xr[sec][rr + 1], x1); unpack8(xr[sec][rr + 2], x2); unpack8(xr[sec][rr + 3], x3);
 #pragma unroll
                   for (int e = 0; e < 8; ++e) { const float a = wv[0][e] * x0[e] + wv[1][e] * x1[e] + wv[2][e] * x2[e] + wv[3][e] * x3[e]; o[e] = siluf_(a); ss += o[e] * o[e]; }
                   if (sec < 2) { ss += __shfl_xor(ss, 1); ss += __shfl_xor(ss, 2); ss += __shfl_xor(ss, 4); ss += __shfl_xor(ss, 8);
-                      const float sc = (1.0f / sqrtf(ss + 1e-6f)) * ((sec == 0) ? 0.08838834764831845f : 1.0f);
+                      const float sc = __builtin_amdgcn_rsqf(ss + 1e-6f) * ((sec == 0) ? 0.08838834764831845f : 1.0f);
 #pragma unroll
                       for (int e = 0; e < 8; ++e) o[e] *= sc; }
                   u32x4 pw; pw.x = pk2(o[0], o[1]); pw.y = pk2(o[2], o[3]); pw.z = pk2(o[4], o[5]); pw.w = pk2(o[6], o[7]);
                   *(LAS u32x4*)(tile + tsw(4 * rs + rr, 8 * cg)) = pw; }
+              __builtin_amdgcn_sched_barrier(0);
           } }
         if (lw == 0) { const int i = lane; const size_t tok = (size_t)tb + i;
             const float bd = BAf[tok * 32 + h], ad = BAf[tok * 32 + 16 + h];
             const float xs = ad + dt_bias[h]; const float sp = (xs > 20.f) ? xs : log1pf(__expf(xs));
             float gc = -__expf(a_log[h]) * sp;
-#pragma unroll
-            for (int o = 1; o < 64; o <<= 1) { const float t = __shfl_up(gc, o); if (lane >= o) gc += t; }
-            const float gl = __shfl(gc, 63);
+            int ln = lane; asm volatile("" : "+v"(ln));
+#pragma unroll
+            for (int o = 1; o < 64; o <<= 1) { const int src = (ln >= o) ? ln - o : ln; const float t = __builtin_bit_cast(float, __builtin_amdgcn_ds_bpermute(src << 2, __builtin_bit_cast(int, gc))); if (ln >= o) gc += t; }
+            const float gl = __builtin_bit_cast(float, __builtin_amdgcn_readlane(__builtin_bit_cast(int, gc), 63));
             SC[i] = sigmoidf_(bd); SC[64 + i] = gc; SC[128 + i] = __expf(gc); SC[192 + i] = __expf(gl - gc);
             if (lane == 0) *(float*)(rec + DR_DL) = __expf(gl); }
-        __syncthreads();
+        LDS_BARRIER();
         { const int I = lw, fr = lane & 15, fq = lane >> 4;
           bf16x8_t ak[4], aq[4];
 #pragma unroll
@@ -684,13 +711,14 @@
 #pragma unroll
               for (int ks = 0; ks < 4; ++ks) { const bf16x8_t bfr = *(const LAS bf16x8_t*)(KH + tsw(16 * J + fr, 32 * ks + 8 * fq)); ckk = MFMA16(ak[ks], bfr, ckk); cqk = MFMA16(aq[ks], bfr, cqk); }
               const int j = 16 * J + fr; const float gcj = SC[64 + j];
-              f32x4 av;
 #pragma unroll
               for (int q = 0; q < 4; ++q) { const int i = 16 * I + 4 * fq + q; const float ex = __expf(fminf(gci[q] - gcj, 0.f));
-                  av[q] = (j < i) ? bti[q] * ckk[q] * ex : 0.f;
-                  *(LAS bf16_t*)(QKS + (i * 64 + j) * 2) = bf16r((j <= i) ? cqk[q] * ex : 0.f); }
-              *(LAS f32x4*)(AT + j * 64 + 16 * I + 4 * fq) = av; } }
-        __syncthreads();
+                  const float av = (j < i) ? bti[q] * ckk[q] * ex : 0.f;
+                  *(LAS bf16_t*)(ABF + (i * 64 + j) * 2) = bf16r(-av);
+                  if (J == I) AD[I * 256 + (4 * fq + q) * 16 + fr] = av;
+                  *(LAS bf16_t*)(QKS + (i * 64 + j) * 2) = bf16r((j <= i) ? cqk[q] * ex : 0.f); } } }
+        LDS_BARRIER();
+        DN_LAUNDER();
 #pragma unroll
         for (int q4 = 0; q4 < 4; ++q4) { const int p = ltid + 256 * q4, mk = p >> 6, lp = p & 63, hh = lp >> 5, rr = lp & 31, mt = mk >> 3, ks = mk & 7, row = 32 * mt + rr;
             const u32x2 a = *(const LAS u32x2*)(QH + tsw(row, 16 * ks + 4 * hh)), b2 = *(const LAS u32x2*)(QH + tsw(row, 16 * ks + 8 + 4 * hh));
@@ -709,32 +737,63 @@
             const u32x2 a = *(const LAS u32x2*)(QKS + (i * 64 + 16 * ks + 4 * hh) * 2), b2 = *(const LAS u32x2*)(QKS + (i * 64 + 16 * ks + 8 + 4 * hh) * 2);
             u32x4 o; o.x = a.x; o.y = a.y; o.z = b2.x; o.w = b2.y;
             *(u32x4*)(rec + DR_QK + p * 16) = o; }
-        float x[64];
-        if (ltid < 128) {
-#pragma unroll
-            for (int i = 0; i < 64; ++i) x[i] = -bf1(*(const LAS bf16_t*)(KH + tsw(i, ltid))) * SC[i] * SC[128 + i];
-        } else {
-#pragma unroll
-            for (int i = 0; i < 64; ++i) x[i] = bf1(*(const LAS bf16_t*)(VH + tsw(i, ltid - 128))) * SC[i];
-        }
-#ifndef DBG_NO_SOLVE
-#pragma unroll
-        for (int j = 0; j < 63; ++j) { const float xj = x[j];
-#pragma unroll
-            for (int b4 = (j + 1) >> 2; b4 < 16; ++b4) { const f32x4 a = *(const LAS f32x4*)(AT + j * 64 + 4 * b4);
-#pragma unroll
-                for (int q = 0; q < 4; ++q) { if (4 * b4 + q > j) x[4 * b4 + q] -= a[q] * xj; } } }
-#endif
-        __syncthreads();
-        if (ltid < 128) {
-#pragma unroll
-            for (int i = 0; i < 64; ++i) *(LAS bf16_t*)(QH + tsw(i, ltid)) = bf16r(x[i]);
-        } else {
-#pragma unroll
-            for (int c8 = 0; c8 < 8; ++c8) { u32x4 o; o.x = pk2(x[8 * c8], x[8 * c8 + 1]); o.y = pk2(x[8 * c8 + 2], x[8 * c8 + 3]); o.z = pk2(x[8 * c8 + 4], x[8 * c8 + 5]); o.w = pk2(x[8 * c8 + 6], x[8 * c8 + 7]);
-                *(LAS u32x4*)(KH + (ltid - 128) * 128 + c8 * 16) = o; }
-        }
-        __syncthreads();
+        if (lw == 0) { const int I = lane >> 4, cc = lane & 15; const LAS float* ad = AD + I * 256;
+            float t[16];
+#pragma unroll
+            for (int i = 0; i < 16; ++i) { float s = 0.f;
+#pragma unroll
+                for (int j = 0; j < i; ++j) s += ad[i * 16 + j] * t[j];
+                t[i] = ((i == cc) ? 1.f : 0.f) - s; }
+#pragma unroll
+            for (int m = 0; m < 16; ++m) *(LAS bf16_t*)(TIB + ((I * 16 + m) * 16 + cc) * 2) = bf16r(t[m]); }
+        LDS_BARRIER();
+        DN_LAUNDER();
+        { const int fr = lane & 15, fq = lane >> 4;
+          const u32x2 z2 = {0u, 0u}; const f32x4 z4 = {0.f, 0.f, 0.f, 0.f};
+          bf16x8_t aT[4], a10, a2x, a3x, a32;
+#pragma unroll
+          for (int I = 0; I < 4; ++I) aT[I] = mk_a(*(const LAS u32x2*)(TIB + ((I * 16 + fr) * 16 + 4 * fq) * 2), z2);
+          a10 = mk_a(*(const LAS u32x2*)(ABF + ((16 + fr) * 64 + 4 * fq) * 2), z2);
+          a2x = mk_a(*(const LAS u32x2*)(ABF + ((32 + fr) * 64 + 4 * fq) * 2), *(const LAS u32x2*)(ABF + ((32 + fr) * 64 + 16 + 4 * fq) * 2));
+          a3x = mk_a(*(const LAS u32x2*)(ABF + ((48 + fr) * 64 + 4 * fq) * 2), *(const LAS u32x2*)(ABF + ((48 + fr) * 64 + 16 + 4 * fq) * 2));
+          a32 = mk_a(*(const LAS u32x2*)(ABF + ((48 + fr) * 64 + 32 + 4 * fq) * 2), z2);
+          float bt[4][4], eg[4][4];
+#pragma unroll
+          for (int I = 0; I < 4; ++I)
+#pragma unroll
+              for (int q = 0; q < 4; ++q) { bt[I][q] = SC[16 * I + 4 * fq + q]; eg[I][q] = SC[128 + 16 * I + 4 * fq + q]; }
+#pragma unroll 1
+          for (int pass = 0; pass < 2; ++pass) {
+#pragma unroll
+              for (int tt = 0; tt < 2; ++tt) { const int col = 16 * (2 * lw + tt) + fr;
+                  f32x4 R[4];
+#pragma unroll
+                  for (int I = 0; I < 4; ++I)
+#pragma unroll
+                      for (int q = 0; q < 4; ++q) { const int row = 16 * I + 4 * fq + q;
+                          R[I][q] = (pass == 0) ? -bf1(*(const LAS bf16_t*)(KH + tsw(row, col))) * bt[I][q] * eg[I][q] : bf1(*(const LAS bf16_t*)(VH + tsw(row, col))) * bt[I][q]; }
+                  const f32x4 X0 = MFMA16(aT[0], mk_b(R[0], z4), z4);
+                  const f32x4 E1 = MFMA16(a10, mk_b(X0, z4), R[1]);
+                  const f32x4 X1 = MFMA16(aT[1], mk_b(E1, z4), z4);
+                  const f32x4 E2 = MFMA16(a2x, mk_b(X0, X1), R[2]);
+                  const f32x4 X2 = MFMA16(aT[2], mk_b(E2, z4), z4);
+                  f32x4 E3 = MFMA16(a3x, mk_b(X0, X1), R[3]);
+                  E3 = MFMA16(a32, mk_b(X2, z4), E3);
+                  const f32x4 X3 = MFMA16(aT[3], mk_b(E3, z4), z4);
+                  if (pass == 0) {
+#pragma unroll
+                      for (int q = 0; q < 4; ++q) { *(LAS bf16_t*)(QH + tsw(4 * fq + q, col)) = bf16r(X0[q]); *(LAS bf16_t*)(QH + tsw(16 + 4 * fq + q, col)) = bf16r(X1[q]);
+                          *(LAS bf16_t*)(QH + tsw(32 + 4 * fq + q, col)) = bf16r(X2[q]); *(LAS bf16_t*)(QH + tsw(48 + 4 * fq + q, col)) = bf16r(X3[q]); }
+                  } else {
+                      u32x2 o; o.x = pk2(X0[0], X0[1]); o.y = pk2(X0[2], X0[3]); *(LAS u32x2*)(KH + col * 128 + (4 * fq) * 2) = o;
+                      o.x = pk2(X1[0], X1[1]); o.y = pk2(X1[2], X1[3]); *(LAS u32x2*)(KH + col * 128 + (16 + 4 * fq) * 2) = o;
+                      o.x = pk2(X2[0], X2[1]); o.y = pk2(X2[2], X2[3]); *(LAS u32x2*)(KH + col * 128 + (32 + 4 * fq) * 2) = o;
+                      o.x = pk2(X3[0], X3[1]); o.y = pk2(X3[2], X3[3]); *(LAS u32x2*)(KH + col * 128 + (48 + 4 * fq) * 2) = o; }
+              }
+              if (pass == 0) LDS_BARRIER();
+          } }
+        LDS_BARRIER();
+        DN_LAUNDER();
 #pragma unroll
         for (int q4 = 0; q4 < 4; ++q4) { const int p = ltid + 256 * q4, mk = p >> 6, lp = p & 63, hh = lp >> 5, rr = lp & 31, mt = mk >> 3, ks = mk & 7, row = 32 * mt + rr;
             const u32x2 a = *(const LAS u32x2*)(QH + tsw(row, 16 * ks + 4 * hh)), b2 = *(const LAS u32x2*)(QH + tsw(row, 16 * ks + 8 + 4 * hh));
@@ -747,105 +806,131 @@
             for (int gq = 0; gq < 4; ++gq) g[gq] = *(const LAS u32x2*)(KH + e * 128 + (32 * ct + 8 * gq + 4 * hh) * 2);
             u32x4 o0, o1; o0.x = g[0].x; o0.y = g[0].y; o0.z = g[1].x; o0.w = g[1].y; o1.x = g[2].x; o1.y = g[2].y; o1.z = g[3].x; o1.w = g[3].y;
             *(u32x4*)(rec + DR_U + p * 32) = o0; *(u32x4*)(rec + DR_U + p * 32 + 16) = o1; }
-        __syncthreads();
-    }
-}
-
-__device__ __forceinline__ void dn_epilogue(Frame& F, LAS unsigned char* Ob, bf16_t* ZD, const float* norm_w, int tok0, int h) {
+        LDS_BARRIER();
+    }
+#undef DN_LAUNDER
+#undef DN_LOADRAW
+}
+
+__device__ __forceinline__ void dn_epilogue(Frame& F, LAS unsigned char* Ob  , const u32x4 (&zr)[4], const f32x4 (&nw)[8], bf16_t* OD, int tok0, int h) {
     const int t2 = F.tid - 256, c = t2 >> 2, cq = t2 & 3;
-    f32x4 ov[8]; float ss = 0.f;
-#pragma unroll
-    for (int k = 0; k < 8; ++k) { ov[k] = *(const LAS f32x4*)(Ob + (c * 128 + 32 * cq + 4 * k) * 4); ss += ov[k][0] * ov[k][0] + ov[k][1] * ov[k][1] + ov[k][2] * ov[k][2] + ov[k][3] * ov[k][3]; }
+    float ov[32]; float ss = 0.f;
+#pragma unroll
+    for (int k = 0; k < 4; ++k) { unpack8(*(const LAS u32x4*)(Ob + (c * 128 + 32 * cq + 8 * k) * 2), ov + 8 * k);
+#pragma unroll
+        for (int e = 0; e < 8; ++e) ss += ov[8 * k + e] * ov[8 * k + e]; }
     ss += __shfl_xor(ss, 1); ss += __shfl_xor(ss, 2);
-    const float rstd = 1.0f / sqrtf(ss * (1.0f / 128.f) + EPS);
-    bf16_t* zp = ZD + (size_t)(tok0 + c) * 2048 + h * 128 + 32 * cq;
-#pragma unroll
-    for (int k2 = 0; k2 < 4; ++k2) { float z[8]; unpack8(*(const u32x4*)(zp + 8 * k2), z);
-        const f32x4 n0 = *(const f32x4*)(norm_w + 32 * cq + 8 * k2), n1 = *(const f32x4*)(norm_w + 32 * cq + 8 * k2 + 4);
+    const float rstd = __builtin_amdgcn_rsqf(ss * (1.0f / 128.f) + EPS);
+    bf16_t* op = OD + (size_t)(tok0 + c) * 2048 + h * 128 + 32 * cq;
+#pragma unroll
+    for (int k2 = 0; k2 < 4; ++k2) { float z[8]; unpack8(zr[k2], z);
         float y[8];
 #pragma unroll
-        for (int e = 0; e < 4; ++e) { y[e] = ov[2 * k2][e] * rstd * n0[e] * siluf_(z[e]); y[4 + e] = ov[2 * k2 + 1][e] * rstd * n1[e] * siluf_(z[4 + e]); }
+        for (int e = 0; e < 4; ++e) { y[e] = ov[8 * k2 + e] * rstd * nw[2 * k2][e] * siluf_(z[e]); y[4 + e] = ov[8 * k2 + 4 + e] * rstd * nw[2 * k2 + 1][e] * siluf_(z[4 + e]); }
         u32x4 o; o.x = pk2(y[0], y[1]); o.y = pk2(y[2], y[3]); o.z = pk2(y[4], y[5]); o.w = pk2(y[6], y[7]);
-        *(u32x4*)(zp + 8 * k2) = o; }
-}
-__device__ __forceinline__ void ph_dn_scan(Frame& F, int it, bf16_t* ZD, const float* norm_w, const unsigned char* DN) {
+        *(u32x4*)(op + 8 * k2) = o; }
+}
+__device__ __forceinline__ void ph_dn_scan(Frame& F, int it, const bf16_t* ZD, bf16_t* OD, const float* norm_w, const unsigned char* DN) {
     const int b = it >> 4, h = it & 15, lane = F.lane, w = F.wave;
     const unsigned char* recs = DN + (size_t)((b * 16 + h) * 64) * DR_BYTES;
+    const __amdgpu_buffer_rsrc_t rsrc = __builtin_amdgcn_make_buffer_rsrc((void*)recs, 0, 64 * DR_BYTES, 0x00020000);
+#define BLD16(voff, soff) __builtin_bit_cast(u32x4, __builtin_amdgcn_raw_buffer_load_b128(rsrc, (voff), (soff), 0))
     LAS unsigned char* Ob = F.lds + 2 * DN_LBUF;
-    for (int k = w; k < 57; k += 8) __builtin_amdgcn_global_load_lds((const unsigned*)(recs + k * 1024 + lane * 16), (LAS unsigned*)(F.lds + k * 1024), 16, 0, 0);
-    f32x16_t S[4];
-#pragma unroll
-    for (int dt = 0; dt < 4; ++dt)
-#pragma unroll
-        for (int i = 0; i < 16; ++i) S[dt][i] = 0.f;
-    u32x4 ucur[2][2], unext[2][2];
-#pragma unroll
-    for (int ct = 0; ct < 2; ++ct) { ucur[ct][0] = (u32x4){0u, 0u, 0u, 0u}; ucur[ct][1] = ucur[ct][0]; unext[ct][0] = ucur[ct][0]; unext[ct][1] = ucur[ct][0]; }
     if (w < 4) {
-#pragma unroll
-        for (int ct = 0; ct < 2; ++ct) { const unsigned char* up = recs + DR_U + ((ct * 4 + w) * 64 + lane) * 32; ucur[ct][0] = *(const u32x4*)up; ucur[ct][1] = *(const u32x4*)(up + 16); } }
-    asm volatile("s_waitcnt vmcnt(0)" ::: "memory");
-    __syncthreads();
+        f32x16_t S[4];
+#pragma unroll
+        for (int dt = 0; dt < 4; ++dt)
+#pragma unroll
+            for (int i = 0; i < 16; ++i) S[dt][i] = 0.f;
+        u32x4 ucur[2][2];
+#pragma unroll
+        for (int ct = 0; ct < 2; ++ct) { ucur[ct][0] = BLD16(lane * 32, DR_U + (ct * 4 + w) * 2048); ucur[ct][1] = BLD16(lane * 32 + 16, DR_U + (ct * 4 + w) * 2048); }
+        LDS_BARRIER();
 #pragma unroll 1
-    for (int n = 0; n < 64; ++n) {
-        LAS unsigned char* buf = F.lds + (n & 1) * DN_LBUF;
-        if (n + 1 < 64) { const unsigned char* rn = recs + (size_t)(n + 1) * DR_BYTES; LAS unsigned char* nb = F.lds + ((n + 1) & 1) * DN_LBUF;
-            for (int k = w; k < 57; k += 8) __builtin_amdgcn_global_load_lds((const unsigned*)(rn + k * 1024 + lane * 16), (LAS unsigned*)(nb + k * 1024), 16, 0, 0);
-            if (w < 4) {
-#pragma unroll
-                for (int ct = 0; ct < 2; ++ct) { const unsigned char* up = rn + DR_U + ((ct * 4 + w) * 64 + lane) * 32; unext[ct][0] = *(const u32x4*)up; unext[ct][1] = *(const u32x4*)(up + 16); } } }
-        f32x16_t o[2];
-#pragma unroll
-        for (int ct = 0; ct < 2; ++ct)
-#pragma unroll
-            for (int i = 0; i < 16; ++i) o[ct][i] = 0.f;
-        if (w < 4) {
+        for (int n = 0; n < 64; ++n) {
+            LAS unsigned char* buf = F.lds + (n & 1) * DN_LBUF;
             const float dl = *(const LAS float*)(buf + DR_DL);
-            bf16x8_t sp[8];
-#pragma unroll
-            for (int ks = 0; ks < 8; ++ks) sp[ks] = packstep(S[ks >> 1], ks & 1);
-            f32x16_t v[2];
+            f32x16_t v[2], o[2];
 #pragma unroll
             for (int ct = 0; ct < 2; ++ct) { float t0[8], t1[8]; unpack8(ucur[ct][0], t0); unpack8(ucur[ct][1], t1);
 #pragma unroll
-                for (int i = 0; i < 8; ++i) { v[ct][i] = t0[i]; v[ct][8 + i] = t1[i]; } }
-#pragma unroll
-            for (int ct = 0; ct < 2; ++ct)
-#pragma unroll
-                for (int ks = 0; ks < 8; ++ks) v[ct] = MFMA32(*(const LAS bf16x8_t*)(buf + DR_W + ((ct * 8 + ks) * 64 + lane) * 16), sp[ks], v[ct]);
-#pragma unroll
-            for (int ct = 0; ct < 2; ++ct)
-#pragma unroll
-                for (int ks = 0; ks < 8; ++ks) o[ct] = MFMA32(*(const LAS bf16x8_t*)(buf + DR_QG + ((ct * 8 + ks) * 64 + lane) * 16), sp[ks], o[ct]);
-            bf16x8_t vp[4];
-#pragma unroll
-            for (int k2 = 0; k2 < 4; ++k2) vp[k2] = packstep(v[k2 >> 1], k2 & 1);
-#pragma unroll
-            for (int ct = 0; ct < 2; ++ct)
-#pragma unroll
-                for (int k2 = 0; k2 < 4; ++k2) { if (ct == 0 && k2 >= 2) continue;
-                    o[ct] = MFMA32(*(const LAS bf16x8_t*)(buf + DR_QK + ((ct * 4 + k2) * 64 + lane) * 16), vp[k2], o[ct]); }
-#pragma unroll
-            for (int dt = 0; dt < 4; ++dt) {
+                for (int i = 0; i < 8; ++i) { v[ct][i] = t0[i]; v[ct][8 + i] = t1[i]; o[ct][i] = 0.f; o[ct][8 + i] = 0.f; } }
+            if (n + 1 < 64) {
+#pragma unroll
+                for (int ct = 0; ct < 2; ++ct) { ucur[ct][0] = BLD16(lane * 32, (n + 1) * DR_BYTES + DR_U + (ct * 4 + w) * 2048); ucur[ct][1] = BLD16(lane * 32 + 16, (n + 1) * DR_BYTES + DR_U + (ct * 4 + w) * 2048); } }
+            bf16x8_t fa[3][4], fb[2][6];
+#define SC_LDA(ks) do { _Pragma("unroll") for (int ct_ = 0; ct_ < 2; ++ct_) { fa[(ks) % 3][2 * ct_] = *(const LAS bf16x8_t*)(buf + DR_W + ((ct_ * 8 + (ks)) * 64 + lane) * 16); fa[(ks) % 3][2 * ct_ + 1] = *(const LAS bf16x8_t*)(buf + DR_QG + ((ct_ * 8 + (ks)) * 64 + lane) * 16); } } while (0)
+#define SC_LDB(k2) do { if ((k2) < 2) fb[(k2) & 1][0] = *(const LAS bf16x8_t*)(buf + DR_QK + ((0 * 4 + (k2)) * 64 + lane) * 16); fb[(k2) & 1][1] = *(const LAS bf16x8_t*)(buf + DR_QK + ((1 * 4 + (k2)) * 64 + lane) * 16); \
+                _Pragma("unroll") for (int dt_ = 0; dt_ < 4; ++dt_) fb[(k2) & 1][2 + dt_] = *(const LAS bf16x8_t*)(buf + DR_KG + ((dt_ * 4 + (k2)) * 64 + lane) * 16); } while (0)
+            SC_LDA(0); SC_LDA(1);
+#pragma unroll
+            for (int ks = 0; ks < 8; ++ks) {
+                if (ks + 2 < 8) SC_LDA(ks + 2); else if (ks == 7) SC_LDB(0);
+                __builtin_amdgcn_sched_barrier(0);
+                const bf16x8_t sp = packstep(S[ks >> 1], ks & 1);
+#pragma unroll
+                for (int ct = 0; ct < 2; ++ct) { v[ct] = MFMA32(fa[ks % 3][2 * ct], sp, v[ct]); o[ct] = MFMA32(fa[ks % 3][2 * ct + 1], sp, o[ct]); }
+                __builtin_amdgcn_sched_barrier(0); }
+#pragma unroll
+            for (int dt = 0; dt < 4; ++dt)
 #pragma unroll
                 for (int i = 0; i < 16; ++i) S[dt][i] *= dl;
 #pragma unroll
-                for (int k2 = 0; k2 < 4; ++k2) S[dt] = MFMA32(*(const LAS bf16x8_t*)(buf + DR_KG + ((dt * 4 + k2) * 64 + lane) * 16), vp[k2], S[dt]); }
-        } else if (n > 0) dn_epilogue(F, Ob, ZD, norm_w, b * SEQ + (n - 1) * 64, h);
-        asm volatile("s_waitcnt vmcnt(0)" ::: "memory");
-        __syncthreads();
-        if (w < 4) {
-#pragma unroll
-            for (int ct = 0; ct < 2; ++ct)
-#pragma unroll
-                for (int i = 0; i < 16; ++i) *(LAS float*)(Ob + ((32 * ct + (i & 3) + 8 * (i >> 2) + 4 * (lane >> 5)) * 128 + 32 * w + (lane & 31)) * 4) = o[ct][i];
-#pragma unroll
-            for (int ct = 0; ct < 2; ++ct) { ucur[ct][0] = unext[ct][0]; ucur[ct][1] = unext[ct][1]; }
-        }
-        __syncthreads();
-    }
-    if (w >= 4) dn_epilogue(F, Ob, ZD, norm_w, b * SEQ + 63 * 64, h);
-    __syncthreads();
+            for (int k2 = 0; k2 < 4; ++k2) {
+                if (k2 + 1 < 4) SC_LDB(k2 + 1);
+                __builtin_amdgcn_sched_barrier(0);
+                const bf16x8_t vp = packstep(v[k2 >> 1], k2 & 1);
+                if (k2 < 2) o[0] = MFMA32(fb[k2 & 1][0], vp, o[0]);
+                o[1] = MFMA32(fb[k2 & 1][1], vp, o[1]);
+#pragma unroll
+                for (int dt = 0; dt < 4; ++dt) S[dt] = MFMA32(fb[k2 & 1][2 + dt], vp, S[dt]);
+                __builtin_amdgcn_sched_barrier(0); }
+#undef SC_LDA
+#undef SC_LDB
+            { LAS unsigned char* ob = Ob + (n & 1) * 16384;
+#pragma unroll
+              for (int ct = 0; ct < 2; ++ct)
+#pragma unroll
+                  for (int i = 0; i < 16; ++i) *(LAS bf16_t*)(ob + ((32 * ct + (i & 3) + 8 * (i >> 2) + 4 * (lane >> 5)) * 128 + 32 * w + (lane & 31)) * 2) = bf16r(o[ct][i]); }
+            LDS_BARRIER();
+        }
+        LDS_BARRIER();
+    } else {
+        const int t2 = F.tid - 256;
+        u32x4 stg[15];
+#pragma unroll
+        for (int k = 0; k < 15; ++k) stg[k] = BLD16(t2 * 16, 4096 * k);
+#pragma unroll
+        for (int k = 0; k < 15; ++k) { const int off = (t2 + 256 * k) * 16; if (off < DN_LBUF) *(LAS u32x4*)(F.lds + off) = stg[k]; }
+        asm volatile("s_waitcnt lgkmcnt(0)" ::: "memory"); __builtin_amdgcn_sched_barrier(0);
+#pragma unroll
+        for (int k = 0; k < 15; ++k) stg[k] = BLD16(t2 * 16, DR_BYTES + 4096 * k);
+        const int zc_ = t2 >> 2, zq_ = t2 & 3;
+        f32x4 nw[8];
+#pragma unroll
+        for (int k = 0; k < 8; ++k) nw[k] = *(const f32x4*)(norm_w + 32 * zq_ + 4 * k);
+        const bf16_t* zp = ZD + (size_t)(b * SEQ + zc_) * 2048 + h * 128 + 32 * zq_;
+        u32x4 zr[4];
+#pragma unroll
+        for (int k = 0; k < 4; ++k) zr[k] = (u32x4){0u, 0u, 0u, 0u};
+        LDS_BARRIER();
+#pragma unroll 1
+        for (int n = 0; n < 64; ++n) {
+            if (n + 1 < 64) { LAS unsigned char* nb = F.lds + ((n + 1) & 1) * DN_LBUF;
+#pragma unroll
+                for (int k = 0; k < 15; ++k) { const int off = (t2 + 256 * k) * 16; if (off < DN_LBUF) *(LAS u32x4*)(nb + off) = stg[k]; } }
+            if (n + 2 < 64) {
+#pragma unroll
+                for (int k = 0; k < 15; ++k) stg[k] = BLD16(t2 * 16, (n + 2) * DR_BYTES + 4096 * k); }
+            if (n > 0) dn_epilogue(F, Ob + ((n - 1) & 1) * 16384, zr, nw, OD, b * SEQ + (n - 1) * 64, h);
+#pragma unroll
+            for (int k = 0; k < 4; ++k) zr[k] = *(const u32x4*)(zp + (size_t)n * 64 * 2048 + 8 * k);
+            LDS_BARRIER();
+        }
+        dn_epilogue(F, Ob + 16384, zr, nw, OD, b * SEQ + 63 * 64, h);
+        LDS_BARRIER();
+    }
+#undef BLD16
 }
 
 __device__ __forceinline__ void ph_dn_naive(Frame& F, const bf16_t* QKVD, bf16_t* ZD, const float* BAf, const float* convw  , const float* a_log, const float* dt_bias, const float* norm_w) {
@@ -914,12 +999,44 @@
     }
 }
 
+#ifndef REP_SCAN
+#define REP_SCAN 1
+#endif
+#ifndef REP_ATTN
+#define REP_ATTN 1
+#endif
+#ifndef REP_P0
+#define REP_P0 1
+#endif
+#ifndef REP_P1
+#define REP_P1 1
+#endif
+#ifndef REP_P2
+#define REP_P2 1
+#endif
+#ifndef REP_P4
+#define REP_P4 1
+#endif
+#ifndef REP_P6
+#define REP_P6 1
+#endif
+#ifndef REP_P8
+#define REP_P8 1
+#endif
+#ifndef REP_P9
+#define REP_P9 1
+#endif
+#ifndef REP_P10
+#define REP_P10 1
+#endif
 __global__ void __launch_bounds__(NTHREADS, 2) mk_fwd(Args args) {
     extern __shared__ __attribute__((aligned(16))) unsigned char lds_raw[];
     Frame F;
     F.lds = (LAS unsigned char*)lds_raw;
     F.tid = threadIdx.x; F.lane = F.tid & 63; F.wave = __builtin_amdgcn_readfirstlane(F.tid >> 6);
-    F.ws = args.ws; F.x = (const float*)args.in[0]; F.pos = (const int*)args.in[1]; F.out = args.out;
+    typedef const __attribute__((address_space(4))) Args* kargs_t;
+    kargs_t ap = (kargs_t)__builtin_amdgcn_kernarg_segment_ptr();
+    F.ws = ap->ws; F.x = (const float*)ap->in[0]; F.pos = (const int*)ap->in[1]; F.out = ap->out;
     unsigned* ctl = (unsigned*)(F.ws + WS_CTL);
     volatile LAS unsigned* MISC = (volatile LAS unsigned*)(F.lds + MISC_OFF);
 #if MK_ONE_LAUNCH
@@ -930,66 +1047,84 @@
 #else
 #define GRID_BAR() do { } while (0)
 #endif
-    const int lo = args.ph_lo, hi = args.ph_hi;
+    const int lo = ap->ph_lo, hi = ap->ph_hi;
     const int G = (int)gridDim.x, bx = (int)blockIdx.x;
-    bf16_t* XN = (bf16_t*)(F.ws + WS_XN); bf16_t* QA = (bf16_t*)(F.ws + WS_QA); bf16_t* KA = (bf16_t*)(F.ws + WS_KA); bf16_t* VA = (bf16_t*)(F.ws + WS_VA);
-    bf16_t* QKVD = (bf16_t*)(F.ws + WS_QKVD); bf16_t* ZD = (bf16_t*)(F.ws + WS_ZD); bf16_t* GA = (bf16_t*)(F.ws + WS_GA); bf16_t* GD = (bf16_t*)(F.ws + WS_GD);
-    float* BAf = (float*)(F.ws + WS_BA); float* ROPE = (float*)(F.ws + WS_ROPE);
-    bf16_t* Y = XN; bf16_t* MIX = QKVD; bf16_t* UF = QKVD; bf16_t* ACT = (bf16_t*)(F.ws + WS_DN); bf16_t* FO = QA;
+#define XN ((bf16_t*)(F.ws + WS_XN))
+#define QA ((bf16_t*)(F.ws + WS_QA))
+#define KA ((bf16_t*)(F.ws + WS_KA))
+#define VA ((bf16_t*)(F.ws + WS_VA))
+#define QKVD ((bf16_t*)(F.ws + WS_QKVD))
+#define ZD ((bf16_t*)(F.ws + WS_ZD))
+#define GA ((bf16_t*)(F.ws + WS_GA))
+#define GD ((bf16_t*)(F.ws + WS_GD))
+#define BAf ((float*)(F.ws + WS_BA))
+#define ROPE ((float*)(F.ws + WS_ROPE))
+#define Y GA
+#define OA XN
+#define MIX QKVD
+#define UF QKVD
+#define ACT ((bf16_t*)(F.ws + WS_DN))
+#define FO QA
+#define OD QKVD
 
     for (int l = 0; l < DEPTH; ++l) {
         const int pb = l * NPH;
 #define IN(p) (lo <= pb + (p) && pb + (p) < hi)
-#define REFRAME() do { int t_ = threadIdx.x; asm volatile("" : "+v"(t_)); F.tid = t_; F.lane = t_ & 63; F.wave = __builtin_amdgcn_readfirstlane(t_ >> 6); } while (0)
+#define REFRAME() do { int t_ = threadIdx.x; asm volatile("" : "+v"(t_)); F.tid = t_; F.lane = t_ & 63; F.wave = __builtin_amdgcn_readfirstlane(t_ >> 6); \
+        ap = (kargs_t)__builtin_amdgcn_kernarg_segment_ptr(); asm volatile("" : "+s"(ap)); F.ws = ap->ws; F.x = (const float*)ap->in[0]; F.pos = (const int*)ap->in[1]; F.out = ap->out; } while (0)
 #define SEAM(p) do { if (pb + (p) + 1 < hi) GRID_BAR(); } while (0)
 #ifndef NO_P0
         if (IN(0)) { REFRAME();
-            ph_convert_weights(F, args, l);
-            if (l == 0) { ph_rope_table(F); ph_norm_first(F, F.x, (const float*)args.in[2], XN); }
+            for (int rep_ = 0; rep_ < REP_P0; ++rep_) { ph_convert_weights(F, ap, l);
+             }
+            if (l == 0) { ph_rope_table(F); ph_norm_first(F, F.x, (const float*)ap->in[2], XN); }
             SEAM(0);
         }
 #endif
 #ifndef NO_P1
         if (IN(1)) { REFRAME();
-            pg8::Gemm g{XN, (const bf16_t*)(F.ws + WT_IN), T, NIN, D}; pg8::StaticOrder S; S.init(T, NIN, G, bx);
+            for (int rep_ = 0; rep_ < REP_P1; ++rep_) { pg8::Gemm g{XN, (const bf16_t*)(F.ws + WT_IN), T, NIN, D}; pg8::StaticOrder S; S.init(T, NIN, G, bx);
             pg8::EpiInProj E{QA, KA, VA, QKVD, ZD, GA, GD, BAf, ROPE};
             pg8::gemm_phase<pg8::EpiInProj, pg8::StaticOrder, true, true>(F.lds, g, S, E);
+             }
             SEAM(1);
         }
 #endif
 #ifndef NO_P2
         if (IN(2)) { REFRAME();
 #ifdef MK_DN_NAIVE
-            ph_dn_naive(F, QKVD, ZD, BAf, (const float*)args.in[5] + (size_t)l * 4 * 6144, (const float*)args.in[6] + l * 16, (const float*)args.in[7] + l * 16, (const float*)args.in[8] + l * 128);
+            ph_dn_naive(F, QKVD, ZD, BAf, (const float*)ap->in[5] + (size_t)l * 4 * 6144, (const float*)ap->in[6] + l * 16, (const float*)ap->in[7] + l * 16, (const float*)ap->in[8] + l * 128);
 #else
-            ph_dn_prep(F, QKVD, BAf, (const float*)args.in[5] + (size_t)l * 4 * 6144, (const float*)args.in[6] + l * 16, (const float*)args.in[7] + l * 16, F.ws + WS_DN);
-#endif
+            for (int rep_ = 0; rep_ < REP_P2; ++rep_) { ph_dn_prep(F, QKVD, BAf, (const float*)ap->in[5] + (size_t)l * 4 * 6144, (const float*)ap->in[6] + l * 16, (const float*)ap->in[7] + l * 16, F.ws + WS_DN);
+ }
+            #endif
             SEAM(2);
         }
 #endif
 #ifndef NO_P3
         if (IN(3)) { REFRAME();
 #ifdef MK_DN_NAIVE
-            ph_attn(F, QA, KA, VA, (const float*)args.in[4] + l * 16, bx, G);
+            ph_attn(F, QA, OA, KA, VA, (const float*)ap->in[4] + l * 16, bx, G);
 #else
             { const int half = G / 2;
-              if (bx < half) { for (int it = bx; it < NB * 16; it += half) ph_dn_scan(F, it, ZD, (const float*)args.in[8] + l * 128, F.ws + WS_DN); }
-              else ph_attn(F, QA, KA, VA, (const float*)args.in[4] + l * 16, bx - half, G - half); }
+              if (bx < half) { for (int rs_ = 0; rs_ < REP_SCAN; ++rs_) for (int it = bx; it < NB * 16; it += half) ph_dn_scan(F, it, ZD, OD, (const float*)ap->in[8] + l * 128, F.ws + WS_DN); }
+              else { for (int ra_ = 0; ra_ < REP_ATTN; ++ra_) ph_attn(F, QA, OA, KA, VA, (const float*)ap->in[4] + l * 16, bx - half, G - half); } }
 #endif
             SEAM(3);
         }
 #endif
 #ifndef NO_P4
         if (IN(4)) { REFRAME();
-            pg8::Gemm g{QA, (const bf16_t*)(F.ws + WT_BA), T, D, D}; pg8::StaticOrder S; S.init(T, D, G, bx);
+            for (int rep_ = 0; rep_ < REP_P4; ++rep_) { pg8::Gemm g{OA, (const bf16_t*)(F.ws + WT_BA), T, D, D}; pg8::StaticOrder S; S.init(T, D, G, bx);
             pg8::EpiGate<0> E{Y, GA};
             pg8::gemm_phase<pg8::EpiGate<0>, pg8::StaticOrder, true, true>(F.lds, g, S, E);
+             }
             SEAM(4);
         }
 #endif
 #ifndef NO_P5
         if (IN(5)) { REFRAME();
-            pg8::Gemm g{ZD, (const bf16_t*)(F.ws + WT_BD), T, D, D}; pg8::StaticOrder S; S.init(T, D, G, bx);
+            pg8::Gemm g{OD, (const bf16_t*)(F.ws + WT_BD), T, D, D}; pg8::StaticOrder S; S.init(T, D, G, bx);
             pg8::EpiGate<1> E{Y, GD};
             pg8::gemm_phase<pg8::EpiGate<1>, pg8::StaticOrder, true, true>(F.lds, g, S, E);
             SEAM(5);
@@ -997,43 +1132,50 @@
 #endif
 #ifndef NO_P6
         if (IN(6)) { REFRAME();
-            pg8::Gemm g{Y, (const bf16_t*)(F.ws + WT_OUT), T, D, D}; pg8::StaticOrder S; S.init(T, D, G, bx);
+            for (int rep_ = 0; rep_ < REP_P6; ++rep_) { pg8::Gemm g{Y, (const bf16_t*)(F.ws + WT_OUT), T, D, D}; pg8::StaticOrder S; S.init(T, D, G, bx);
             pg8::EpiPlain E{MIX, D};
             pg8::gemm_phase<pg8::EpiPlain, pg8::StaticOrder, true, true>(F.lds, g, S, E);
+             }
             SEAM(6);
         }
 #endif
 #ifndef NO_P7
         if (IN(7)) { REFRAME();
-            ph_norm_res(F, MIX, (const float*)args.in[12] + (size_t)l * D, (l == 0) ? F.x : (const float*)F.out, F.out, (const float*)args.in[13] + (size_t)l * D, XN);
+            ph_norm_res(F, MIX, (const float*)ap->in[12] + (size_t)l * D, (l == 0) ? F.x : (const float*)F.out, F.out, (const float*)ap->in[13] + (size_t)l * D, XN);
             SEAM(7);
         }
 #endif
 #ifndef NO_P8
         if (IN(8)) { REFRAME();
-            pg8::Gemm g{XN, (const bf16_t*)(F.ws + WT_UP), T, NUP, D}; pg8::StaticOrder S; S.init(T, NUP, G, bx);
+            for (int rep_ = 0; rep_ < REP_P8; ++rep_) { pg8::Gemm g{XN, (const bf16_t*)(F.ws + WT_UP), T, NUP, D}; pg8::StaticOrder S; S.init(T, NUP, G, bx);
             pg8::EpiPlain E{UF, NUP};
             pg8::gemm_phase<pg8::EpiPlain, pg8::StaticOrder, true, true>(F.lds, g, S, E);
+             }
             SEAM(8);
         }
 #endif
 #ifndef NO_P9
         if (IN(9)) { REFRAME();
-            ph_ffn_act(F, UF, (const float*)args.in[15] + (size_t)l * 3 * NUP, (const float*)args.in[16] + (size_t)l * NUP, ACT);
+            for (int rep_ = 0; rep_ < REP_P9; ++rep_) { ph_ffn_act(F, UF, (const float*)ap->in[15] + (size_t)l * 3 * NUP, (const float*)ap->in[16] + (size_t)l * NUP, ACT);
+             }
             SEAM(9);
         }
 #endif
 #ifndef NO_P10
         if (IN(10)) { REFRAME();
-            pg8::Gemm g{ACT, (const bf16_t*)(F.ws + WT_DOWN), T, D, DFF}; pg8::StaticOrder S; S.init(T, D, G, bx);
+            for (int rep_ = 0; rep_ < REP_P10; ++rep_) { pg8::Gemm g{ACT, (const bf16_t*)(F.ws + WT_DOWN), T, D, DFF}; pg8::StaticOrder S; S.init(T, D, G, bx);
             pg8::EpiPlain E{FO, D};
             pg8::gemm_phase<pg8::EpiPlain, pg8::StaticOrder, true, true>(F.lds, g, S, E);
+             }
             SEAM(10);
         }
 #endif
 #ifndef NO_P11
         if (IN(11)) { REFRAME();
-            ph_norm_res(F, FO, (const float*)args.in[18] + (size_t)l * D, (const float*)F.out, F.out, (l + 1 < DEPTH) ? (const float*)args.in[2] + (size_t)(l + 1) * D : nullptr, XN);
+#ifdef MK_PROBE_NORM
+            ph_norm_res(F, FO, (const float*)ap->in[18] + (size_t)l * D, (const float*)F.out, (float*)(F.ws + WS_QKVD), (const float*)ap->in[2], (bf16_t*)(F.ws + WS_QKVD + 256 * MiB));
+#endif
+            ph_norm_res(F, FO, (const float*)ap->in[18] + (size_t)l * D, (const float*)F.out, F.out, (l + 1 < DEPTH) ? (const float*)ap->in[2] + (size_t)(l + 1) * D : nullptr, XN);
             SEAM(11);
         }
 #endif
@@ -1042,6 +1184,23 @@
 #undef SEAM
     }
 }
+#undef XN
+#undef QA
+#undef KA
+#undef VA
+#undef QKVD
+#undef ZD
+#undef GA
+#undef GD
+#undef BAf
+#undef ROPE
+#undef Y
+#undef OA
+#undef MIX
+#undef UF
+#undef ACT
+#undef FO
+#undef OD
 
 extern "C" void kernel_launch(void* const* d_in, const int* in_sizes, int n_in, void* d_out, int out_size, void* d_ws, size_t ws_size, hipStream_t stream) {
     static int grid = 0;
@@ -1063,6 +1222,10 @@
     a.ph_lo = 0; a.ph_hi = NPHASES;
     hipLaunchKernelGGL(mk_fwd, dim3(grid), dim3(NTHREADS), LDS_BYTES, stream, a);
 #else
-    for (int p = 0; p < NPHASES; ++p) { a.ph_lo = p; a.ph_hi = p + 1; hipLaunchKernelGGL(mk_fwd, dim3(grid), dim3(NTHREADS), LDS_BYTES, stream, a); }
-#endif
-}
+    for (int p = 0; p < NPHASES; ++p) { a.ph_lo = p; a.ph_hi = p + 1; hipLaunchKernelGGL(mk_fwd, dim3(grid), dim3(NTHREADS), LDS_BYTES, stream, a);
+#ifdef MK_PROBE_DUP_PHASE
+        if (p % NPH == MK_PROBE_DUP_PHASE) hipLaunchKernelGGL(mk_fwd, dim3(grid), dim3(NTHREADS), LDS_BYTES, stream, a);
+#endif
+    }
+#endif
+}
```

After: 22.25 ms. -3.8%, faster.
